# Kernel optimization log

Hardware: AMD Instinct MI355X
Metric: run time of the kernel (lower is better)

## Reference

```python
"""Hybrid decoder block with parallel gated token mixers and adaLN conditioning.

Inputs: x (BATCH, SEQ, D_MODEL) float32 residual stream, c (BATCH, D_MODEL) float32
per-sequence conditioning vector, plus per-layer parameters stacked on a leading
DEPTH axis. Output: (BATCH, SEQ, D_MODEL).

Per layer:
  mod = Linear(silu(c)) -> shift1, scale1, gate1, shift2, scale2, gate2
  h   = RMSNorm(x) * (1 + scale1) + shift1
  [u_ssm | cB | cC | cx | g_ssm | g_conv] = h @ W_in   (single combined input projection)
  y_ssm  = GLU(Re(C state) + D u)   with S5 MIMO complex-diagonal state per 16-channel group
  y_conv = cB * causal_depthwise_conv3(cC * cx)
  m = sigmoid(g_ssm) * (y_ssm @ P_ssm) + sigmoid(g_conv) * (y_conv @ P_conv)
  x = x + gate1 * (m @ W_out)
  x = x + gate2 * SquaredReLU-MLP(RMSNorm(x) * (1 + scale2) + shift2)
Final RMSNorm.
"""
import math
import jax, jax.numpy as jnp
from jax import lax

D_MODEL = 1024
BATCH = 32
SEQ = 2048
DEPTH = 1

D_SSM = D_MODEL // 2
SSM_GROUP = 16
N_SSM_GROUPS = D_SSM // SSM_GROUP
SSM_STATE = 64
D_CONV = D_MODEL // 2
CONV_WIDTH = 3
D_FF = 4 * D_MODEL
N_BRANCH = 2
N_MOD = 6
RMS_EPS = 1e-6
DT_MIN = 1e-3
DT_MAX = 1e-1
IN_COLS = D_SSM + 3 * D_CONV + N_BRANCH * D_MODEL


def rmsnorm(x, g):
    xf = x.astype(jnp.float32)
    y = xf * lax.rsqrt(jnp.mean(xf * xf, axis=-1, keepdims=True) + RMS_EPS)
    return (y * g.astype(jnp.float32)).astype(x.dtype)


def modulate(h, shift, scale):
    return h * (1 + scale[:, None, :]) + shift[:, None, :]


def s5_mimo(u, lam_re, lam_im, log_dt, b_re, b_im, c_re, c_im, d_skip):
    """u (B,L,G,H) -> (B,L,G,H). Per group g: complex diagonal state of size P,
    zero-order-hold discretisation, causal linear recurrence via associative scan."""
    f32 = jnp.float32
    n_len = u.shape[1]
    u32 = u.astype(f32)
    lam = lax.complex(lam_re.astype(f32), lam_im.astype(f32))
    dt = jnp.exp(log_dt.astype(f32))[:, None]
    lam_bar = jnp.exp(lam * dt)
    b = lax.complex(b_re.astype(f32), b_im.astype(f32))
    b_bar = ((lam_bar - 1) / lam)[..., None] * b
    bu = jnp.einsum('blgh,gph->blgp', u32.astype(jnp.complex64), b_bar)
    a = jnp.broadcast_to(lam_bar[None, None], (1, n_len) + lam_bar.shape)

    def combine(e1, e2):
        a1, s1 = e1
        a2, s2 = e2
        return a1 * a2, a2 * s1 + s2

    _, states = lax.associative_scan(combine, (a, bu), axis=1)
    c = lax.complex(c_re.astype(f32), c_im.astype(f32))
    y = jnp.real(jnp.einsum('blgp,ghp->blgh', states, c))
    y = y + d_skip.astype(f32) * u32
    return y.astype(u.dtype)


def short_gated_conv(cx, cb, cc, conv_w):
    """y = B * conv_w3(C * x), depthwise causal width-3 conv over positions. (B,L,Dc)"""
    v = cc * cx
    w = conv_w.astype(v.dtype)[:, None, :]
    y = lax.conv_general_dilated(
        v, w, window_strides=(1,), padding=[(CONV_WIDTH - 1, 0)],
        dimension_numbers=('NWC', 'WIO', 'NWC'), feature_group_count=D_CONV)
    return cb * y


def setup_inputs(seed: int = 0) -> dict:
    key = jax.random.key(seed)
    ks = jax.random.split(key, 24)
    f32 = jnp.float32
    G, H, P = N_SSM_GROUPS, SSM_GROUP, SSM_STATE

    def nrm(k, shape, scale):
        return jax.random.normal(k, shape, f32) * scale

    x = jax.random.normal(ks[0], (BATCH, SEQ, D_MODEL), f32)
    c = jax.random.normal(ks[1], (BATCH, D_MODEL), f32)
    norm1_g = 1.0 + nrm(ks[2], (DEPTH, D_MODEL), 0.02)
    norm2_g = 1.0 + nrm(ks[3], (DEPTH, D_MODEL), 0.02)
    w_ada = nrm(ks[4], (DEPTH, D_MODEL, N_MOD * D_MODEL), 0.5 * D_MODEL ** -0.5)
    b_ada = nrm(ks[5], (DEPTH, N_MOD * D_MODEL), 0.01)
    w_in = nrm(ks[6], (DEPTH, D_MODEL, IN_COLS), D_MODEL ** -0.5)
    lam_re = -0.5 + nrm(ks[7], (DEPTH, G, P), 0.02)
    lam_im = math.pi * jnp.arange(P, dtype=f32)[None, None, :] + nrm(ks[8], (DEPTH, G, P), 0.02)
    log_dt = jax.random.uniform(ks[9], (DEPTH, G), f32, math.log(DT_MIN), math.log(DT_MAX))
    b_re = nrm(ks[10], (DEPTH, G, P, H), (2 * H) ** -0.5)
    b_im = nrm(ks[11], (DEPTH, G, P, H), (2 * H) ** -0.5)
    c_re = nrm(ks[12], (DEPTH, G, H, P), P ** -0.5)
    c_im = nrm(ks[13], (DEPTH, G, H, P), P ** -0.5)
    d_skip = nrm(ks[14], (DEPTH, D_SSM), 1.0)
    w_glu = nrm(ks[15], (DEPTH, D_SSM, D_SSM), D_SSM ** -0.5)
    b_glu = nrm(ks[16], (DEPTH, D_SSM), 0.01)
    conv_w = nrm(ks[17], (DEPTH, CONV_WIDTH, D_CONV), CONV_WIDTH ** -0.5)
    w_proj_ssm = nrm(ks[18], (DEPTH, D_SSM, D_MODEL), D_SSM ** -0.5)
    w_proj_conv = nrm(ks[19], (DEPTH, D_CONV, D_MODEL), D_CONV ** -0.5)
    w_out = nrm(ks[20], (DEPTH, D_MODEL, D_MODEL), D_MODEL ** -0.5)
    w_ff1 = nrm(ks[21], (DEPTH, D_MODEL, D_FF), D_MODEL ** -0.5)
    w_ff2 = nrm(ks[22], (DEPTH, D_FF, D_MODEL), D_FF ** -0.5)
    final_g = 1.0 + nrm(ks[23], (D_MODEL,), 0.02)
    return {"x": x, "c": c, "norm1_g": norm1_g, "norm2_g": norm2_g,
            "w_ada": w_ada, "b_ada": b_ada, "w_in": w_in,
            "lam_re": lam_re, "lam_im": lam_im, "log_dt": log_dt,
            "b_re": b_re, "b_im": b_im, "c_re": c_re, "c_im": c_im,
            "d_skip": d_skip, "w_glu": w_glu, "b_glu": b_glu, "conv_w": conv_w,
            "w_proj_ssm": w_proj_ssm, "w_proj_conv": w_proj_conv, "w_out": w_out,
            "w_ff1": w_ff1, "w_ff2": w_ff2, "final_g": final_g}


def reference(x, c, norm1_g, norm2_g, w_ada, b_ada, w_in, lam_re, lam_im, log_dt,
              b_re, b_im, c_re, c_im, d_skip, w_glu, b_glu, conv_w,
              w_proj_ssm, w_proj_conv, w_out, w_ff1, w_ff2, final_g):
    n_b, n_len, _ = x.shape
    split_at = [D_SSM, D_SSM + D_CONV, D_SSM + 2 * D_CONV, D_SSM + 3 * D_CONV,
                D_SSM + 3 * D_CONV + D_MODEL]
    c_act = jax.nn.silu(c)
    for l in range(DEPTH):
        mod = c_act @ w_ada[l] + b_ada[l]
        sh1, sc1, g1, sh2, sc2, g2 = jnp.split(mod, N_MOD, axis=-1)

        h = modulate(rmsnorm(x, norm1_g[l]), sh1, sc1)
        p = h @ w_in[l]
        u_s, cb, cc, cx, gate_s, gate_c = jnp.split(p, split_at, axis=-1)

        u_g = u_s.reshape(n_b, n_len, N_SSM_GROUPS, SSM_GROUP)
        y_s = s5_mimo(u_g, lam_re[l], lam_im[l], log_dt[l], b_re[l], b_im[l],
                      c_re[l], c_im[l], d_skip[l].reshape(N_SSM_GROUPS, SSM_GROUP))
        y_s = jax.nn.gelu(y_s.reshape(n_b, n_len, D_SSM))
        y_s = y_s * jax.nn.sigmoid(y_s @ w_glu[l] + b_glu[l])

        y_c = short_gated_conv(cx, cb, cc, conv_w[l])

        merged = (jax.nn.sigmoid(gate_s) * (y_s @ w_proj_ssm[l])
                  + jax.nn.sigmoid(gate_c) * (y_c @ w_proj_conv[l]))
        x = x + g1[:, None, :] * (merged @ w_out[l])

        h2 = modulate(rmsnorm(x, norm2_g[l]), sh2, sc2)
        f = jnp.square(jax.nn.relu(h2 @ w_ff1[l])) @ w_ff2[l]
        x = x + g2[:, None, :] * f
    return rmsnorm(x, final_g)
```

## Files before the change

### kernel.hip

```cpp
#include <hip/hip_runtime.h>
#include <cstdio>
#include <cstdint>

#define LAS __attribute__((address_space(3)))
#define GAS __attribute__((address_space(1)))
typedef unsigned short bf16_t;
typedef short bf16x8 __attribute__((ext_vector_type(8)));
typedef float f32x4 __attribute__((ext_vector_type(4)));
typedef float f32x2 __attribute__((ext_vector_type(2)));
typedef unsigned u32x4 __attribute__((ext_vector_type(4)));
typedef unsigned u32x2 __attribute__((ext_vector_type(2)));

#ifndef MK_N_LAUNCHES
#define MK_N_LAUNCHES 1
#endif
#ifndef XP_MODE
#define XP_MODE 4
#endif
#ifndef REP_MASK
#define REP_MASK 0
#endif

constexpr int D = 1024, BATCH = 32, SEQ = 2048, M = BATCH * SEQ, NPANEL = M / 256;
constexpr int DS = 512, DC = 512, DFF = 4096, INC = 4096, NMOD = 6;
constexpr int NG = 32, NH = 16, NP = 64, CT = 16, NCH = SEQ / CT;
constexpr float RMS_EPS = 1e-6f;

constexpr size_t MiB = 1u << 20;
constexpr size_t WS_CTL = 0, CTL_ZERO_BYTES = 1 * MiB;
constexpr size_t WS_MOD = 1 * MiB;
constexpr size_t WS_WIN = 2 * MiB;
constexpr size_t WS_WGLU = 10 * MiB;
constexpr size_t WS_PSSM = 11 * MiB;
constexpr size_t WS_PCONV = 12 * MiB;
constexpr size_t WS_WOUT = 13 * MiB;
constexpr size_t WS_W1 = 15 * MiB;
constexpr size_t WS_W2 = 23 * MiB;
constexpr size_t WS_BT1 = 31 * MiB;
constexpr size_t WS_BT2 = 33 * MiB;
constexpr size_t WS_L16 = 41 * MiB;
constexpr size_t WS_HN = 48 * MiB;
constexpr size_t WS_U = 176 * MiB;
constexpr size_t WS_CB = 240 * MiB;
constexpr size_t WS_V = 304 * MiB;
constexpr size_t WS_YG = 368 * MiB;
constexpr size_t WS_PANEL = 432 * MiB;
constexpr size_t PANEL_BYTES = 2 * MiB, PL_GS = 0, PL_GC = 512 * 1024, PL_MG = 1024 * 1024, PL_YS = 1536 * 1024, PL_YC = 1792 * 1024;
constexpr size_t WS_END = 944 * MiB;
constexpr int CW_TMO = 0, CW_BAR = 4096;

constexpr int RING_BYTES = 131072;
constexpr int MISC_OFF = 143360;
constexpr int LDS_BYTES = 147456;
constexpr int SSM_SOFF = 65536;
constexpr int NWAVES = 8;

#define RLX_AGENT __ATOMIC_RELAXED, __HIP_MEMORY_SCOPE_AGENT
#define LDS_WAIT() asm volatile("s_waitcnt lgkmcnt(0)" ::: "memory")
#define VM_WAIT() asm volatile("s_waitcnt vmcnt(0)" ::: "memory")

__device__ __forceinline__ unsigned f2bf(float f) { unsigned u = __builtin_bit_cast(unsigned, f); return (u + 0x7fffu + ((u >> 16) & 1u)) >> 16; }
__device__ __forceinline__ unsigned pk2(float lo, float hi) { return f2bf(lo) | (f2bf(hi) << 16); }
__device__ __forceinline__ unsigned cvt_pk_bf16(float lo, float hi) { unsigned r; asm volatile("v_cvt_pk_bf16_f32 %0, %1, %2" : "=v"(r) : "v"(lo), "v"(hi)); return r; }
__device__ __forceinline__ float bf_lo(unsigned w) { return __uint_as_float(w << 16); }
__device__ __forceinline__ float bf_hi(unsigned w) { return __uint_as_float(w & 0xffff0000u); }
__device__ __forceinline__ float fsigmoid(float v) { return __builtin_amdgcn_rcpf(1.0f + __expf(-v)); }
__device__ __forceinline__ float gelu_tanh(float v) { const float u = 0.7978845608028654f * (v + 0.044715f * v * v * v); return v * __builtin_amdgcn_rcpf(1.0f + __expf(-2.0f * u)); }
__device__ __forceinline__ float wave_sum(float v) {
#pragma unroll
    for (int o = 1; o < 64; o <<= 1) v += __shfl_xor(v, o);
    return v;
}

namespace pg8 {
constexpr int BM = 256, BK = 64, HALF = 128, HTB = HALF * BK * 2, STAGE_BYTES = 8 * HTB;
__device__ __forceinline__ int lds_byte(int r, int c) { const int st = (r >> 4) * 2 + (c >> 5), rr = r & 15, cc = c & 31, ob = rr * 64 + cc * 2; return st * 1024 + (ob ^ (((ob >> 9) & 1) << 5)); }
__device__ __forceinline__ void stage_rc(int b, int& R, int& C) { const int st = b / 1024, sb = b % 1024, swz = sb ^ (((sb >> 9) & 1) << 5); R = (st >> 1) * 16 + swz / 64; C = (st & 1) * 32 + (swz % 64) / 2; }
__device__ __forceinline__ int perm32(int rho) { const int n = rho >> 4, i = rho & 15; return 8 * (i >> 2) + 4 * n + (i & 3); }

struct UnitD { const char* A; const char* B; int pm; int pn; int part; int pad; };

template <class Epi, class Sched, bool ALIGN_EPI, bool SP2>
__device__ __forceinline__ void gemm_phase(LAS unsigned char* lds, const int K, const Sched& S, const Epi& E) {
    int tid_ = threadIdx.x; asm volatile("" : "+v"(tid_));
    const int tid = tid_, wid = __builtin_amdgcn_readfirstlane(tid >> 6), lane = tid & 63, wr = wid >> 2, wc = wid & 3, fr = lane & 15, fq = lane >> 4;
    const int nt = K / BK;
    unsigned voffA[2], voffB[2];
#pragma unroll
    for (int i = 0; i < 2; ++i) { int R, C; stage_rc(tid * 16 + i * 8192, R, C); const int Rb = Epi::PERM ? ((R & ~31) + perm32(R & 31)) : R;
        voffA[i] = (unsigned)(R * K + C) * 2u; voffB[i] = (unsigned)(Rb * K + C) * 2u; }
    const size_t kstep = (size_t)(BK * 2);
    const size_t hstep = (size_t)HALF * K * 2;
    const unsigned ldsw = (unsigned)wid * 1024u;
    const int aoff = lds_byte(wr * 64 + fr, fq * 8), boff = lds_byte(wc * 32 + fr, fq * 8);
#define PG8_SA(b, h) (((b) * 2 + (h)) * HTB)
#define PG8_SB(b, h) ((4 + (b) * 2 + (h)) * HTB)
#define PG8_STAGE(bufoff, gbase, voff) do { _Pragma("unroll") for (int _i = 0; _i < 2; ++_i) \
        __builtin_amdgcn_global_load_lds((const unsigned*)((const char*)(gbase) + (voff)[_i]), (LAS unsigned*)(lds + (bufoff) + ldsw + _i * 8192), 16, 0, 0); } while (0)
#define PG8_LDA(dst, b, h) do { _Pragma("unroll") for (int m = 0; m < 4; ++m) _Pragma("unroll") for (int k = 0; k < 2; ++k) dst[m][k] = *(const LAS bf16x8*)(lds + PG8_SA(b, h) + aoff + m * 2048 + k * 1024); } while (0)
#define PG8_LDB(dst, b, h) do { _Pragma("unroll") for (int n = 0; n < 2; ++n) _Pragma("unroll") for (int k = 0; k < 2; ++k) dst[n][k] = *(const LAS bf16x8*)(lds + PG8_SB(b, h) + boff + n * 2048 + k * 1024); } while (0)
#define PG8_MMA(ai, bj, At, Bt) do { __builtin_amdgcn_s_setprio(1); _Pragma("unroll") for (int m = 0; m < 4; ++m) _Pragma("unroll") for (int n = 0; n < 2; ++n) _Pragma("unroll") for (int k = 0; k < 2; ++k) \
        acc[ai][bj][m][n] = __builtin_amdgcn_mfma_f32_16x16x32_bf16(Bt[n][k], At[m][k], acc[ai][bj][m][n], 0, 0, 0); __builtin_amdgcn_s_setprio(0); } while (0)
#define PG8_WAIT_V(n) asm volatile("s_waitcnt vmcnt(" #n ")" ::: "memory")
#define PG8_WAIT_L(n) asm volatile("s_waitcnt lgkmcnt(" #n ")" ::: "memory")
#define PG8_BAR __builtin_amdgcn_s_barrier()
#define PG8_SCHED __builtin_amdgcn_sched_barrier(0)
    UnitD cur, nxt; int ui = 0;
    if (!S.next(0, cur)) return;
    f32x4 acc[2][2][4][2];
#pragma unroll
    for (int a = 0; a < 2; ++a)
#pragma unroll
        for (int b = 0; b < 2; ++b)
#pragma unroll
            for (int m = 0; m < 4; ++m)
#pragma unroll
                for (int n = 0; n < 2; ++n) acc[a][b][m][n] = (f32x4){0.f, 0.f, 0.f, 0.f};
    bf16x8 At[4][2], B0[2][2], B1[2][2];
    const char* cA = cur.A; const char* cB = cur.B;
    if constexpr (SP2) {
        PG8_STAGE(PG8_SB(0, 0), cB, voffB); PG8_STAGE(PG8_SB(0, 1), cB + hstep, voffB); PG8_STAGE(PG8_SA(0, 0), cA, voffA); PG8_STAGE(PG8_SA(0, 1), cA + hstep, voffA);
        if (wr == 1) PG8_BAR;
        PG8_WAIT_V(2); PG8_BAR;
        PG8_STAGE(PG8_SB(1, 0), cB + kstep, voffB); PG8_STAGE(PG8_SA(1, 0), cA + kstep, voffA); PG8_STAGE(PG8_SB(1, 1), cB + hstep + kstep, voffB);
        PG8_WAIT_V(6); PG8_BAR;
    } else {
        PG8_STAGE(PG8_SB(0, 0), cB, voffB); PG8_STAGE(PG8_SA(0, 0), cA, voffA); PG8_STAGE(PG8_SB(0, 1), cB + hstep, voffB); PG8_STAGE(PG8_SA(0, 1), cA + hstep, voffA);
        if (wr == 1) PG8_BAR;
        PG8_WAIT_V(4); PG8_BAR;
        PG8_STAGE(PG8_SB(1, 0), cB + kstep, voffB); PG8_STAGE(PG8_SA(1, 0), cA + kstep, voffA); PG8_STAGE(PG8_SB(1, 1), cB + hstep + kstep, voffB);
        PG8_WAIT_V(6); PG8_BAR;
    }
    for (;;) {
        const bool has_next = S.next(ui + 1, nxt);
        const char* nA = has_next ? nxt.A : cA; const char* nB = has_next ? nxt.B : cB;
        for (int t = 0; t < nt; t += 2) {
            const bool last = (t == nt - 2);
            const char* a1 = cA + (size_t)(t + 1) * kstep;
            const char* a2 = last ? nA : cA + (size_t)(t + 2) * kstep; const char* b2 = last ? nB : cB + (size_t)(t + 2) * kstep;
            const char* a3 = a2 + kstep; const char* b3 = b2 + kstep;
            if constexpr (SP2) {
            PG8_LDB(B0, 0, 0); PG8_LDB(B1, 0, 1); PG8_SCHED; PG8_LDA(At, 0, 0); PG8_STAGE(PG8_SA(1, 1), a1 + hstep, voffA);
            PG8_WAIT_V(8); PG8_WAIT_L(0); PG8_BAR; PG8_MMA(0, 0, At, B0); PG8_MMA(0, 1, At, B1); PG8_BAR; PG8_SCHED;
            PG8_LDA(At, 0, 1); PG8_STAGE(PG8_SB(0, 0), b2, voffB); PG8_STAGE(PG8_SB(0, 1), b2 + hstep, voffB); PG8_STAGE(PG8_SA(0, 0), a2, voffA);
            PG8_WAIT_V(8); PG8_WAIT_L(0); PG8_BAR; PG8_MMA(1, 0, At, B0); PG8_MMA(1, 1, At, B1); PG8_BAR; PG8_SCHED;
            PG8_LDB(B0, 1, 0); PG8_LDB(B1, 1, 1); PG8_SCHED; PG8_LDA(At, 1, 0); PG8_STAGE(PG8_SA(0, 1), a2 + hstep, voffA);
            PG8_WAIT_V(8); PG8_WAIT_L(0); PG8_BAR; PG8_MMA(0, 0, At, B0); PG8_MMA(0, 1, At, B1); PG8_BAR; PG8_SCHED;
            PG8_LDA(At, 1, 1); PG8_STAGE(PG8_SB(1, 0), b3, voffB); PG8_STAGE(PG8_SB(1, 1), b3 + hstep, voffB); PG8_STAGE(PG8_SA(1, 0), a3, voffA);
            PG8_WAIT_V(8); PG8_WAIT_L(0); PG8_BAR; PG8_MMA(1, 0, At, B0); PG8_MMA(1, 1, At, B1); PG8_BAR; PG8_SCHED;
            } else {
            PG8_LDB(B0, 0, 0); PG8_SCHED; PG8_LDA(At, 0, 0); PG8_STAGE(PG8_SA(1, 1), a1 + hstep, voffA);
            PG8_WAIT_L(8); PG8_BAR; PG8_WAIT_L(0); PG8_MMA(0, 0, At, B0); PG8_BAR; PG8_SCHED;
            PG8_LDB(B1, 0, 1); PG8_STAGE(PG8_SB(0, 0), b2, voffB);
            PG8_BAR; PG8_WAIT_L(0); PG8_MMA(0, 1, At, B1); PG8_BAR;
            PG8_LDA(At, 0, 1); PG8_STAGE(PG8_SA(0, 0), a2, voffA);
            PG8_BAR; PG8_WAIT_L(0); PG8_MMA(1, 0, At, B0); PG8_BAR; PG8_SCHED;
            PG8_STAGE(PG8_SB(0, 1), b2 + hstep, voffB);
            PG8_WAIT_V(6); PG8_BAR; PG8_MMA(1, 1, At, B1); PG8_BAR;
            PG8_LDB(B0, 1, 0); PG8_SCHED; PG8_LDA(At, 1, 0); PG8_STAGE(PG8_SA(0, 1), a2 + hstep, voffA);
            PG8_WAIT_L(8); PG8_BAR; PG8_WAIT_L(0); PG8_MMA(0, 0, At, B0); PG8_BAR; PG8_SCHED;
            PG8_LDB(B1, 1, 1); PG8_STAGE(PG8_SB(1, 0), b3, voffB);
            PG8_BAR; PG8_WAIT_L(0); PG8_MMA(0, 1, At, B1); PG8_BAR;
            PG8_LDA(At, 1, 1); PG8_STAGE(PG8_SA(1, 0), a3, voffA);
            PG8_BAR; PG8_WAIT_L(0); PG8_MMA(1, 0, At, B0); PG8_BAR; PG8_SCHED;
            PG8_STAGE(PG8_SB(1, 1), b3 + hstep, voffB);
            PG8_WAIT_V(6); PG8_BAR; PG8_MMA(1, 1, At, B1); PG8_BAR;
            }
        }
        if constexpr (ALIGN_EPI) { if (wr == 0) PG8_BAR; }
        const bool zero = E(acc, cur, wr, wc, fr, fq);
        if (!has_next) break;
        if (zero) {
#pragma unroll
        for (int a = 0; a < 2; ++a)
#pragma unroll
            for (int b = 0; b < 2; ++b)
#pragma unroll
                for (int m = 0; m < 4; ++m)
#pragma unroll
                    for (int n = 0; n < 2; ++n) acc[a][b][m][n] = (f32x4){0.f, 0.f, 0.f, 0.f};
        }
        cur = nxt; cA = nA; cB = nB; ++ui;
        if constexpr (ALIGN_EPI) { if (wr == 1) PG8_BAR; }
    }
    PG8_WAIT_V(0);
    if constexpr (!ALIGN_EPI) { if (wr == 0) PG8_BAR; }
    PG8_BAR;
#undef PG8_SA
#undef PG8_SB
#undef PG8_STAGE
#undef PG8_LDA
#undef PG8_LDB
#undef PG8_MMA
#undef PG8_WAIT_V
#undef PG8_WAIT_L
#undef PG8_BAR
#undef PG8_SCHED
}
}
using pg8::UnitD;

struct SchedGrp {
    const char* A0; const char* A1; const char* B0; const char* B1; size_t astep, bstep; int NT, nparts, vcu, G;
    __device__ __forceinline__ bool next(int i, UnitD& u) const {
        const int part = nparts == 2 ? (i & 1) : 0, j = nparts == 2 ? (i >> 1) : i;
        int pm, pn;
        if (G == 256) {
            const int x32 = vcu & ~31, l = vcu & 31;
            if (NT == 2) { if (j >= 2) return false; pm = x32 + 16 * j + (l >> 1); pn = l & 1; }
            else { const int ntg = NT >> 2; if (j >= NT) return false; pm = x32 + 8 * (j / ntg) + (l >> 2); pn = 4 * (j % ntg) + (l & 3); }
        } else { const long id = (long)j * G + vcu; if (id >= (long)NPANEL * NT) return false; pm = (int)(id / NT); pn = (int)(id % NT); }
        u.A = (part ? A1 : A0) + (size_t)pm * astep; u.B = (part ? B1 : B0) + (size_t)pn * bstep; u.pm = pm; u.pn = pn; u.part = part; u.pad = 0; return true;
    }
};

#define EPI_ROWS for (int ai = 0; ai < 2; ++ai) _Pragma("unroll") for (int m = 0; m < 4; ++m)
#define PANEL_PTR(pm, off) ((bf16_t*)(panels + (size_t)(pm) * PANEL_BYTES + (off)))
struct EpiIn { static constexpr bool PERM = true;
    bf16_t* U; bf16_t* CB; bf16_t* V; unsigned char* panels;
    __device__ __forceinline__ bool operator()(f32x4 (&acc)[2][2][4][2], const UnitD& u, int wr, int wc, int fr, int fq) const {
        asm volatile("" : "+v"(fr), "+v"(fq));
        const int pn = u.pn, cb8 = wc * 32 + 8 * fq, row0 = u.pm * 256;
        if (pn < 2) {
#pragma unroll
            EPI_ROWS { const int rowl = ai * 128 + wr * 64 + m * 16 + fr;
#pragma unroll
                for (int bj = 0; bj < 2; ++bj) { const int c = pn * 256 + bj * 128 + cb8; const f32x4 v0 = acc[ai][bj][m][0], v1 = acc[ai][bj][m][1];
                    u32x4 w; w.x = cvt_pk_bf16(v0[0], v0[1]); w.y = cvt_pk_bf16(v0[2], v0[3]); w.z = cvt_pk_bf16(v1[0], v1[1]); w.w = cvt_pk_bf16(v1[2], v1[3]);
                    *(u32x4*)(U + ((size_t)(c >> 4) * M + (size_t)(row0 + rowl)) * 16 + (c & 15)) = w; } }
        } else if (pn < 4) {
#pragma unroll
            EPI_ROWS { const int rowl = ai * 128 + wr * 64 + m * 16 + fr;
#pragma unroll
                for (int bj = 0; bj < 2; ++bj) { const int c = (pn - 2) * 256 + bj * 128 + cb8; const f32x4 v0 = acc[ai][bj][m][0], v1 = acc[ai][bj][m][1];
                    u32x4 w; w.x = cvt_pk_bf16(v0[0], v0[1]); w.y = cvt_pk_bf16(v0[2], v0[3]); w.z = cvt_pk_bf16(v1[0], v1[1]); w.w = cvt_pk_bf16(v1[2], v1[3]);
                    *(u32x4*)(CB + (size_t)(row0 + rowl) * DC + c) = w; } }
        } else if (pn < 8) {
#pragma unroll
            EPI_ROWS { const int rowl = ai * 128 + wr * 64 + m * 16 + fr; const int c = (pn - 4) * 128 + cb8;
                const f32x4 v0 = acc[ai][0][m][0] * acc[ai][1][m][0], v1 = acc[ai][0][m][1] * acc[ai][1][m][1];
                u32x4 w; w.x = cvt_pk_bf16(v0[0], v0[1]); w.y = cvt_pk_bf16(v0[2], v0[3]); w.z = cvt_pk_bf16(v1[0], v1[1]); w.w = cvt_pk_bf16(v1[2], v1[3]);
                *(u32x4*)(V + (size_t)(row0 + rowl) * DC + c) = w; }
        } else {
            bf16_t* dst = PANEL_PTR(u.pm, pn < 12 ? PL_GS : PL_GC); const float lo = pn < 12 ? 0.f : 1e-9f;
#pragma unroll
            EPI_ROWS { const int rowl = ai * 128 + wr * 64 + m * 16 + fr;
#pragma unroll
                for (int bj = 0; bj < 2; ++bj) { const int c = ((pn - 8) & 3) * 256 + bj * 128 + cb8; f32x4 v0 = acc[ai][bj][m][0], v1 = acc[ai][bj][m][1];
#pragma unroll
                    for (int j = 0; j < 4; ++j) { v0[j] = fmaxf(fsigmoid(v0[j]), lo); v1[j] = fmaxf(fsigmoid(v1[j]), lo); }
                    u32x4 w; w.x = cvt_pk_bf16(v0[0], v0[1]); w.y = cvt_pk_bf16(v0[2], v0[3]); w.z = cvt_pk_bf16(v1[0], v1[1]); w.w = cvt_pk_bf16(v1[2], v1[3]);
                    *(u32x4*)(dst + (size_t)rowl * D + c) = w; } }
        }
        return true;
    }
};
struct EpiGlu { static constexpr bool PERM = true;
    const bf16_t* YG; const float* bglu; unsigned char* panels;
    __device__ __forceinline__ bool operator()(f32x4 (&acc)[2][2][4][2], const UnitD& u, int wr, int wc, int fr, int fq) const {
        asm volatile("" : "+v"(fr), "+v"(fq));
        const int cb8 = wc * 32 + 8 * fq, row0 = u.pm * 256; bf16_t* YS = PANEL_PTR(u.pm, PL_YS);
#pragma unroll
        for (int bj = 0; bj < 2; ++bj) { const int c = u.pn * 256 + bj * 128 + cb8; const f32x4 b0 = *(const f32x4*)(bglu + c), b1 = *(const f32x4*)(bglu + c + 4);
#pragma unroll
            EPI_ROWS { const int rowl = ai * 128 + wr * 64 + m * 16 + fr;
                const u32x4 y = *(const u32x4*)(YG + (size_t)(row0 + rowl) * DS + c); const f32x4 z0 = acc[ai][bj][m][0] + b0, z1 = acc[ai][bj][m][1] + b1;
                u32x4 w; w.x = cvt_pk_bf16(bf_lo(y.x) * fsigmoid(z0[0]), bf_hi(y.x) * fsigmoid(z0[1])); w.y = cvt_pk_bf16(bf_lo(y.y) * fsigmoid(z0[2]), bf_hi(y.y) * fsigmoid(z0[3]));
                w.z = cvt_pk_bf16(bf_lo(y.z) * fsigmoid(z1[0]), bf_hi(y.z) * fsigmoid(z1[1])); w.w = cvt_pk_bf16(bf_lo(y.w) * fsigmoid(z1[2]), bf_hi(y.w) * fsigmoid(z1[3]));
                *(u32x4*)(YS + (size_t)rowl * DS + c) = w; } }
        return true;
    }
};
struct EpiMerge { static constexpr bool PERM = true;
    unsigned char* panels;
    __device__ __forceinline__ bool operator()(f32x4 (&acc)[2][2][4][2], const UnitD& u, int wr, int wc, int fr, int fq) const {
        asm volatile("" : "+v"(fr), "+v"(fq));
        const int cb8 = wc * 32 + 8 * fq; const bf16_t* GS = PANEL_PTR(u.pm, PL_GS); const bf16_t* GC = PANEL_PTR(u.pm, PL_GC); bf16_t* MG = PANEL_PTR(u.pm, PL_MG);
        if (u.part == 0) {
#pragma unroll
            EPI_ROWS { const int rowl = ai * 128 + wr * 64 + m * 16 + fr;
#pragma unroll
                for (int bj = 0; bj < 2; ++bj) { const int c = u.pn * 256 + bj * 128 + cb8;
                    const u32x4 a = *(const u32x4*)(GS + (size_t)rowl * D + c), b = *(const u32x4*)(GC + (size_t)rowl * D + c);
                    f32x4 r0, r1;
                    r0[0] = bf_lo(a.x) * __builtin_amdgcn_rcpf(bf_lo(b.x)); r0[1] = bf_hi(a.x) * __builtin_amdgcn_rcpf(bf_hi(b.x)); r0[2] = bf_lo(a.y) * __builtin_amdgcn_rcpf(bf_lo(b.y)); r0[3] = bf_hi(a.y) * __builtin_amdgcn_rcpf(bf_hi(b.y));
                    r1[0] = bf_lo(a.z) * __builtin_amdgcn_rcpf(bf_lo(b.z)); r1[1] = bf_hi(a.z) * __builtin_amdgcn_rcpf(bf_hi(b.z)); r1[2] = bf_lo(a.w) * __builtin_amdgcn_rcpf(bf_lo(b.w)); r1[3] = bf_hi(a.w) * __builtin_amdgcn_rcpf(bf_hi(b.w));
                    acc[ai][bj][m][0] *= r0; acc[ai][bj][m][1] *= r1; } }
            return false;
        }
#pragma unroll
        EPI_ROWS { const int rowl = ai * 128 + wr * 64 + m * 16 + fr;
#pragma unroll
            for (int bj = 0; bj < 2; ++bj) { const int c = u.pn * 256 + bj * 128 + cb8; const u32x4 b = *(const u32x4*)(GC + (size_t)rowl * D + c);
                const f32x4 v0 = acc[ai][bj][m][0], v1 = acc[ai][bj][m][1];
                u32x4 w; w.x = cvt_pk_bf16(v0[0] * bf_lo(b.x), v0[1] * bf_hi(b.x)); w.y = cvt_pk_bf16(v0[2] * bf_lo(b.y), v0[3] * bf_hi(b.y));
                w.z = cvt_pk_bf16(v1[0] * bf_lo(b.z), v1[1] * bf_hi(b.z)); w.w = cvt_pk_bf16(v1[2] * bf_lo(b.w), v1[3] * bf_hi(b.w));
                *(u32x4*)(MG + (size_t)rowl * D + c) = w; } }
        return true;
    }
};
struct EpiRes { static constexpr bool PERM = false;
    const float* base; const float* mod; float* out; int goff; int zero_gate;
    __device__ __forceinline__ bool operator()(f32x4 (&acc)[2][2][4][2], const UnitD& u, int wr, int wc, int fr, int fq) const {
        asm volatile("" : "+v"(fr), "+v"(fq));
        const int col0 = u.pn * 256 + wc * 32 + 4 * fq; const float* gate = mod + (size_t)(u.pm >> 3) * (NMOD * D) + goff;
        const float* bp = base + (size_t)u.pm * 256 * D; float* op = out + (size_t)u.pm * 256 * D;
        f32x4 gv[2][2];
#pragma unroll
        for (int bj = 0; bj < 2; ++bj)
#pragma unroll
            for (int n = 0; n < 2; ++n) { gv[bj][n] = *(const f32x4*)(gate + col0 + bj * 128 + n * 16); if (zero_gate) gv[bj][n] = (f32x4){0.f, 0.f, 0.f, 0.f}; }
#pragma unroll
        EPI_ROWS { const size_t off = (size_t)(ai * 128 + wr * 64 + m * 16 + fr) * D + col0;
#pragma unroll
            for (int bj = 0; bj < 2; ++bj)
#pragma unroll
                for (int n = 0; n < 2; ++n) { const f32x4 bs = *(const f32x4*)(bp + off + bj * 128 + n * 16); *(f32x4*)(op + off + bj * 128 + n * 16) = bs + gv[bj][n] * acc[ai][bj][m][n]; }
            asm volatile("" ::: "memory"); }
        return true;
    }
};
struct EpiRelu2 { static constexpr bool PERM = true;
    unsigned char* panels;
    __device__ __forceinline__ bool operator()(f32x4 (&acc)[2][2][4][2], const UnitD& u, int wr, int wc, int fr, int fq) const {
        asm volatile("" : "+v"(fr), "+v"(fq));
        const int cb8 = wc * 32 + 8 * fq; bf16_t* HID = PANEL_PTR(u.pm, 0);
#pragma unroll
        EPI_ROWS { const int rowl = ai * 128 + wr * 64 + m * 16 + fr;
#pragma unroll
            for (int bj = 0; bj < 2; ++bj) { const int c = u.pn * 256 + bj * 128 + cb8; f32x4 v0 = acc[ai][bj][m][0], v1 = acc[ai][bj][m][1];
#pragma unroll
                for (int j = 0; j < 4; ++j) { const float a = fmaxf(v0[j], 0.f), b = fmaxf(v1[j], 0.f); v0[j] = a * a; v1[j] = b * b; }
                u32x4 w; w.x = cvt_pk_bf16(v0[0], v0[1]); w.y = cvt_pk_bf16(v0[2], v0[3]); w.z = cvt_pk_bf16(v1[0], v1[1]); w.w = cvt_pk_bf16(v1[2], v1[3]);
                *(u32x4*)(HID + (size_t)rowl * DFF + c) = w; } }
        return true;
    }
};

#define XB_TMO      128
#define XB_XCNT(j)  (256  + 64 * (j))
#define XB_XSUB(j)  (1280 + 64 * (j))
#define XB_XGEN(j)  (2304 + 64 * (j))
#define XB_TOP      3328
#define XB_TOPGEN   3392
#define XCD_BAR_WORDS 3456
#define XB_SPIN_CAP (1u << 18)
__device__ __forceinline__ unsigned xb_ld(unsigned* p)              { return __hip_atomic_load(p, __ATOMIC_RELAXED, __HIP_MEMORY_SCOPE_AGENT); }
__device__ __forceinline__ unsigned xb_add(unsigned* p, unsigned v) { return __hip_atomic_fetch_add(p, v, __ATOMIC_RELAXED, __HIP_MEMORY_SCOPE_AGENT); }
__device__ __forceinline__ unsigned xb_xcc_id() { return (unsigned)__builtin_amdgcn_s_getreg((3 << 11) | 20) & 0xFu; }
#define XB_SPIN(cond, bar) do { unsigned _sp = 0; while (cond) { __builtin_amdgcn_s_sleep(1); \
    if ((++_sp & 255u) == 0u) { if (xb_ld(&(bar)[XB_TMO])) break; if (_sp > XB_SPIN_CAP) { atomicAdd(&(bar)[XB_TMO], 1u); break; } } } } while (0)
struct XcdBarrier { unsigned* bar; unsigned x; volatile LAS unsigned* st; };
__device__ __forceinline__ XcdBarrier xcd_barrier_post(unsigned* bar, volatile LAS unsigned* st) {
    XcdBarrier b; b.bar = bar; b.x = xb_xcc_id(); b.st = st;
    if (threadIdx.x == 0) (void)xb_add(&bar[XB_XCNT(b.x)], 1u);
    return b;
}
__device__ __forceinline__ void xcd_barrier_complete(unsigned* bar, unsigned x, unsigned& nloc, unsigned& nx) {
    const unsigned G = gridDim.x * gridDim.y * gridDim.z;
    unsigned sum, cnt, mine, sp = 0u;
    for (;;) {
        sum = 0u; cnt = 0u; mine = 0u;
#pragma unroll
        for (unsigned j = 0; j < 16; ++j) { const unsigned c = xb_ld(&bar[XB_XCNT(j)]); sum += c; cnt += (c > 0u) ? 1u : 0u; mine = (j == x) ? c : mine; }
        if (sum == G) break;
        __builtin_amdgcn_s_sleep(1);
        if ((++sp & 255u) == 0u) { if (xb_ld(&bar[XB_TMO])) break; if (sp > XB_SPIN_CAP) { atomicAdd(&bar[XB_TMO], 1u); break; } }
    }
    nloc = mine > 0u ? mine : 1u; nx = cnt > 0u ? cnt : 1u;
}
__device__ __forceinline__ void xcd_barrier(const XcdBarrier& b) {
    asm volatile("s_waitcnt vmcnt(0)" ::: "memory");
    __syncthreads();
    if (threadIdx.x == 0) {
        unsigned* bar = b.bar;
        __builtin_amdgcn_s_waitcnt(0);
        unsigned nloc = b.st[0], nx = b.st[1];
        if (nloc == 0u) { xcd_barrier_complete(bar, b.x, nloc, nx); b.st[0] = nloc; b.st[1] = nx; }
        const unsigned old = xb_add(&bar[XB_XSUB(b.x)], 1u);
        const unsigned gen = old / nloc;
        if (old + 1u == (gen + 1u) * nloc) {
            __builtin_amdgcn_fence(__ATOMIC_RELEASE, "agent");
            asm volatile("s_waitcnt vmcnt(0)" ::: "memory");
            const unsigned og = xb_add(&bar[XB_TOP], 1u);
            const unsigned tg = og / nx;
            if (og + 1u == (tg + 1u) * nx) xb_add(&bar[XB_TOPGEN], 1u);
            else XB_SPIN(xb_ld(&bar[XB_TOPGEN]) == tg, bar);
            __builtin_amdgcn_fence(__ATOMIC_ACQUIRE, "agent");
            xb_add(&bar[XB_XGEN(b.x)], 1u);
            asm volatile("s_waitcnt vmcnt(0)" ::: "memory");
        } else {
            XB_SPIN(xb_ld(&bar[XB_XGEN(b.x)]) == gen, bar);
            __builtin_amdgcn_fence(__ATOMIC_ACQUIRE, "agent");
            asm volatile("s_waitcnt vmcnt(0)" ::: "memory");
        }
    }
    __syncthreads();
}

__device__ __forceinline__ void transpose_item(const float* W, int K, int N, bf16_t* WT, int k0, int ns0, int nd0, LAS float* scr, int lane) {
#pragma unroll 8
    for (int i = 0; i < 32; ++i) { const int kk = 2 * i + (lane >> 5); scr[kk * 33 + (lane & 31)] = W[(size_t)(k0 + kk) * N + ns0 + (lane & 31)]; }
    LDS_WAIT(); asm volatile("" ::: "memory");
    const int c = lane & 7;
#pragma unroll
    for (int j = 0; j < 4; ++j) { const int n = (lane >> 3) + 8 * j; const LAS float* s = scr + (8 * c) * 33 + n;
        u32x4 o; o.x = pk2(s[0 * 33], s[1 * 33]); o.y = pk2(s[2 * 33], s[3 * 33]); o.z = pk2(s[4 * 33], s[5 * 33]); o.w = pk2(s[6 * 33], s[7 * 33]);
        *(u32x4*)(WT + (size_t)(nd0 + n) * K + k0 + 8 * c) = o; }
    LDS_WAIT(); asm volatile("" ::: "memory");
}
__device__ __forceinline__ int map_in(int nd) {
    if (nd < 1024 || nd >= 2048) return nd;
    const int t = (nd - 1024) >> 8, i = (nd - 1024) & 255;
    return i < 128 ? 1024 + 128 * t + i : 1536 + 128 * t + (i - 128);
}

__device__ __forceinline__ void mod_item(LAS unsigned char* lds, int cg, const float* c, const float* w_ada, const float* b_ada, float* mod, int tid, int wave, int lane) {
    LAS float* cact = (LAS float*)lds;
    for (int i = tid; i < BATCH * D; i += 512) { const float v = c[i]; cact[i] = v * __builtin_amdgcn_rcpf(1.0f + __expf(-v)); }
    __syncthreads();
    float acc[32];
#pragma unroll
    for (int b = 0; b < 32; ++b) acc[b] = 0.f;
    const float* wp = w_ada + (size_t)(wave * 128) * (NMOD * D) + cg * 64 + lane;
    for (int k4 = 0; k4 < 32; ++k4) {
        const float w0 = wp[(size_t)(4 * k4 + 0) * (NMOD * D)], w1 = wp[(size_t)(4 * k4 + 1) * (NMOD * D)], w2 = wp[(size_t)(4 * k4 + 2) * (NMOD * D)], w3 = wp[(size_t)(4 * k4 + 3) * (NMOD * D)];
#pragma unroll
        for (int b = 0; b < 32; ++b) { const f32x4 cv = *(const LAS f32x4*)(cact + b * D + wave * 128 + 4 * k4); acc[b] += cv[0] * w0 + cv[1] * w1 + cv[2] * w2 + cv[3] * w3; }
    }
    __syncthreads();
    LAS float* part = (LAS float*)lds;
#pragma unroll
    for (int b = 0; b < 32; ++b) part[(wave * 32 + b) * 64 + lane] = acc[b];
    __syncthreads();
#pragma unroll
    for (int i = 0; i < 4; ++i) { const int o = tid + 512 * i, b = o >> 6, col = o & 63; float s = 0.f;
#pragma unroll
        for (int w = 0; w < 8; ++w) s += part[(w * 32 + b) * 64 + col];
        mod[b * (NMOD * D) + cg * 64 + col] = s + b_ada[cg * 64 + col]; }
    __syncthreads();
}

__device__ __forceinline__ void ssm_mats_item(LAS unsigned char* lds, int g, const float* lam_re, const float* lam_im, const float* log_dt, const float* b_re, const float* b_im,
                                              const float* c_re, const float* c_im, const float* d_skip, bf16_t* Bt1, bf16_t* Bt2, float* lam16, int tid) {
    LAS float* pwr = (LAS float*)lds; LAS float* pwi = pwr + 17 * 64;
    LAS float* bbr = pwi + 17 * 64;   LAS float* bbi = bbr + 1024;
    LAS float* ccr = bbi + 1024;      LAS float* cci = ccr + 1024;
    LAS float* km = cci + 1024;
    LAS float* dsk = km + 4096;
    const float dt = expf(log_dt[g]);
    for (int i = tid; i < 17 * 64; i += 512) { const int tau = i >> 6, p = i & 63; const float lr = lam_re[g * NP + p], li = lam_im[g * NP + p];
        const float e = expf((float)tau * lr * dt), ang = (float)tau * li * dt; pwr[i] = e * cosf(ang); pwi[i] = e * sinf(ang); }
    for (int i = tid; i < 1024; i += 512) { const int p = i >> 4, h = i & 15; const float lr = lam_re[g * NP + p], li = lam_im[g * NP + p];
        const float a = lr * dt, th = li * dt, em1 = expm1f(a), ct = cosf(th), st = sinf(th), sh = sinf(0.5f * th);
        const float nr = em1 * ct - 2.f * sh * sh, ni = (em1 + 1.f) * st;
        const float den = lr * lr + li * li, qr = (nr * lr + ni * li) / den, qi = (ni * lr - nr * li) / den;
        const float br = b_re[(g * NP + p) * NH + h], bi = b_im[(g * NP + p) * NH + h];
        bbr[i] = qr * br - qi * bi; bbi[i] = qr * bi + qi * br; }
    for (int i = tid; i < 1024; i += 512) { ccr[i] = c_re[g * 1024 + i]; cci[i] = c_im[g * 1024 + i]; }
    if (tid < 16) dsk[tid] = d_skip[g * NH + tid];
    __syncthreads();
    for (int i = tid; i < 4096; i += 512) { const int tau = i >> 8, h = (i >> 4) & 15, hp = i & 15; float s = 0.f;
        for (int p = 0; p < 64; ++p) { const float cr = ccr[h * 64 + p], ci = cci[h * 64 + p], pr = pwr[tau * 64 + p], pi = pwi[tau * 64 + p];
            const float xr = cr * pr - ci * pi, xi = cr * pi + ci * pr; s += xr * bbr[p * 16 + hp] - xi * bbi[p * 16 + hp]; }
        km[i] = s; }
    __syncthreads();
    bf16_t* B2g = Bt2 + (size_t)g * 256 * 512; bf16_t* B1g = Bt1 + (size_t)g * 128 * 256;
    for (int i = tid; i < 256 * 32; i += 512) { const int n = i >> 5, k8 = i & 31, j = n >> 4, h = n & 15, jp = k8 >> 1, hp0 = (k8 & 1) * 8; float v[8];
#pragma unroll
        for (int e = 0; e < 8; ++e) { float x = 0.f; if (j >= jp) { x = km[((j - jp) * 16 + h) * 16 + hp0 + e]; if (j == jp && h == hp0 + e) x += dsk[h]; } v[e] = x; }
        u32x4 o; o.x = pk2(v[0], v[1]); o.y = pk2(v[2], v[3]); o.z = pk2(v[4], v[5]); o.w = pk2(v[6], v[7]);
        *(u32x4*)(B2g + (size_t)n * 512 + k8 * 8) = o; }
    for (int i = tid; i < 256 * 64; i += 512) { const int n = i >> 6, p = i & 63, j = n >> 4, h = n & 15;
        const float cr = ccr[h * 64 + p], ci = cci[h * 64 + p], pr = pwr[(j + 1) * 64 + p], pi = pwi[(j + 1) * 64 + p];
        const float xr = cr * pr - ci * pi, xi = cr * pi + ci * pr; const unsigned a = f2bf(xr), b = f2bf(-xi);
        u32x2 o; o.x = a | (a << 16); o.y = b | (b << 16);
        *(u32x2*)(B2g + (size_t)n * 512 + 256 + 4 * p) = o; }
    for (int i = tid; i < 128 * 32; i += 512) { const int n = i >> 5, k8 = i & 31, p = n >> 1, im = n & 1, jp = k8 >> 1, hp0 = (k8 & 1) * 8; float v[8];
        const float pr = pwr[(15 - jp) * 64 + p], pi = pwi[(15 - jp) * 64 + p];
#pragma unroll
        for (int e = 0; e < 8; ++e) { const float br = bbr[p * 16 + hp0 + e], bi = bbi[p * 16 + hp0 + e]; v[e] = im ? (pr * bi + pi * br) : (pr * br - pi * bi); }
        u32x4 o; o.x = pk2(v[0], v[1]); o.y = pk2(v[2], v[3]); o.z = pk2(v[4], v[5]); o.w = pk2(v[6], v[7]);
        *(u32x4*)(B1g + (size_t)n * 256 + k8 * 8) = o; }
    if (tid < 64) { lam16[(g * 64 + tid) * 2] = pwr[16 * 64 + tid]; lam16[(g * 64 + tid) * 2 + 1] = pwi[16 * 64 + tid]; }
    __syncthreads();
}

__device__ __forceinline__ void norm_mod_rows(const float* src, const float* gvec, const float* shift, const float* scale, bf16_t* dst, int wave, int lane) {
    asm volatile("" : "+v"(lane));
    f32x4 gs[4], sh[4];
#pragma unroll
    for (int j = 0; j < 4; ++j) { const int col = 4 * lane + 256 * j; const f32x4 g = *(const f32x4*)(gvec + col), sc = *(const f32x4*)(scale + col); gs[j] = g * (sc + 1.0f); sh[j] = *(const f32x4*)(shift + col); }
    for (int r = wave; r < 256; r += NWAVES) {
        const f32x4* xr = (const f32x4*)(src + (size_t)r * D) + lane; f32x4 v[4]; float s = 0.f;
#pragma unroll
        for (int j = 0; j < 4; ++j) { v[j] = xr[64 * j]; s += (v[j][0] * v[j][0] + v[j][1] * v[j][1]) + (v[j][2] * v[j][2] + v[j][3] * v[j][3]); }
        const float rstd = rsqrtf(wave_sum(s) * (1.f / D) + RMS_EPS);
        unsigned long long* o8 = (unsigned long long*)(dst + (size_t)r * D) + lane;
#pragma unroll
        for (int j = 0; j < 4; ++j) { const f32x4 y = v[j] * rstd * gs[j] + sh[j]; o8[64 * j] = (unsigned long long)cvt_pk_bf16(y[0], y[1]) | ((unsigned long long)cvt_pk_bf16(y[2], y[3]) << 32); }
    }
}
__device__ __forceinline__ void final_norm_rows(float* io, const float* gvec, int wave, int lane) {
    asm volatile("" : "+v"(lane));
    f32x4 g[4];
#pragma unroll
    for (int j = 0; j < 4; ++j) g[j] = *(const f32x4*)(gvec + 4 * lane + 256 * j);
    for (int r = wave; r < 256; r += NWAVES) {
        f32x4* xr = (f32x4*)(io + (size_t)r * D) + lane; f32x4 v[4]; float s = 0.f;
#pragma unroll
        for (int j = 0; j < 4; ++j) { v[j] = xr[64 * j]; s += (v[j][0] * v[j][0] + v[j][1] * v[j][1]) + (v[j][2] * v[j][2] + v[j][3] * v[j][3]); }
        const float rstd = rsqrtf(wave_sum(s) * (1.f / D) + RMS_EPS);
#pragma unroll
        for (int j = 0; j < 4; ++j) xr[64 * j] = v[j] * rstd * g[j];
    }
}
__device__ __forceinline__ void conv_panel(const bf16_t* CB, const bf16_t* V, const float* conv_w, bf16_t* YC, int pm, int tid) {
    asm volatile("" : "+v"(tid));
    const int cp = tid & 63, rg = tid >> 6, c0 = cp * 8, r0 = rg * 32, t0 = (pm & 7) * 256 + r0;
    float w[3][8];
#pragma unroll
    for (int k = 0; k < 3; ++k)
#pragma unroll
        for (int e = 0; e < 8; ++e) w[k][e] = conv_w[k * DC + c0 + e];
    const bf16_t* vp = V + ((size_t)pm * 256 + r0) * DC + c0; const bf16_t* cbp = CB + ((size_t)pm * 256 + r0) * DC + c0;
    u32x4 vm2 = (u32x4){0u, 0u, 0u, 0u}, vm1 = (u32x4){0u, 0u, 0u, 0u};
    if (t0 >= 2) { vm2 = *(const u32x4*)(vp - 2 * DC); vm1 = *(const u32x4*)(vp - DC); }
    for (int r = 0; r < 32; ++r) {
        const u32x4 v0 = *(const u32x4*)(vp + (size_t)r * DC), cb = *(const u32x4*)(cbp + (size_t)r * DC);
        float y[8];
#pragma unroll
        for (int q = 0; q < 4; ++q) {
            y[2 * q]     = bf_lo(cb[q]) * (w[0][2 * q] * bf_lo(vm2[q]) + w[1][2 * q] * bf_lo(vm1[q]) + w[2][2 * q] * bf_lo(v0[q]));
            y[2 * q + 1] = bf_hi(cb[q]) * (w[0][2 * q + 1] * bf_hi(vm2[q]) + w[1][2 * q + 1] * bf_hi(vm1[q]) + w[2][2 * q + 1] * bf_hi(v0[q]));
        }
        u32x4 o; o.x = cvt_pk_bf16(y[0], y[1]); o.y = cvt_pk_bf16(y[2], y[3]); o.z = cvt_pk_bf16(y[4], y[5]); o.w = cvt_pk_bf16(y[6], y[7]);
        *(u32x4*)(YC + (size_t)(r0 + r) * DC + c0) = o;
        vm2 = vm1; vm1 = v0;
    }
}

__device__ __forceinline__ void ssm_phase(LAS unsigned char* lds, const bf16_t* U, const bf16_t* Bt1, const bf16_t* Bt2, const float* lam16, bf16_t* YG, int vcu, int G, int tid, int wave, int lane) {
    asm volatile("" : "+v"(tid), "+v"(lane));
    const int fr = lane & 15, fq = lane >> 4;
    for (int it0 = vcu * 4; it0 < NG * BATCH; it0 += 4 * G) {
        const int g = it0 >> 5;
        bf16x8 b1f[8], b2f[2][16];
        const bf16_t* B1g = Bt1 + (size_t)g * 128 * 256; const bf16_t* B2g = Bt2 + (size_t)g * 256 * 512;
#pragma unroll
        for (int kk = 0; kk < 8; ++kk) b1f[kk] = *(const bf16x8*)(B1g + (size_t)(16 * wave + fr) * 256 + 32 * kk + 8 * fq);
#pragma unroll
        for (int nt = 0; nt < 2; ++nt)
#pragma unroll
            for (int kk = 0; kk < 16; ++kk) b2f[nt][kk] = *(const bf16x8*)(B2g + (size_t)(16 * (2 * wave + nt) + fr) * 512 + 32 * kk + 8 * fq);
        const float l16r = lam16[(g * 64 + lane) * 2], l16i = lam16[(g * 64 + lane) * 2 + 1];
        if (tid < 128) ((LAS unsigned*)(lds + SSM_SOFF))[tid] = 0u;
#pragma unroll 1
        for (int i = 0; i < 4; ++i) {
            const int b = (it0 & 31) + i;
            const bf16_t* Ub = U + ((size_t)g * M + (size_t)b * SEQ) * 16;
#pragma unroll
            for (int q = 0; q < 8; ++q) { const int piece = tid + 512 * q, row = piece >> 5, slot = piece & 31; const u32x4 val = *(const u32x4*)(Ub + (size_t)piece * 8);
                *(LAS u32x4*)(lds + row * 512 + ((slot ^ (row & 15)) << 4)) = val; }
            __syncthreads();
#pragma unroll 1
            for (int r = 0; r < 8; ++r) { f32x4 acc = (f32x4){0.f, 0.f, 0.f, 0.f}; const int row = 16 * r + fr;
#pragma unroll
                for (int kk = 0; kk < 8; ++kk) { const bf16x8 af = *(const LAS bf16x8*)(lds + row * 512 + (((4 * kk + fq) ^ fr) << 4)); acc = __builtin_amdgcn_mfma_f32_16x16x32_bf16(b1f[kk], af, acc, 0, 0, 0); }
                const int rho = row + 1; *(LAS f32x4*)(lds + SSM_SOFF + rho * 512 + (((4 * wave + fq) ^ (rho & 15)) << 4)) = acc; }
            __syncthreads();
            if (wave == 0) { float sr = 0.f, si = 0.f;
#pragma unroll 8
                for (int c = 0; c < NCH; ++c) { const int rho = c + 1; LAS f32x2* ap = (LAS f32x2*)(lds + SSM_SOFF + rho * 512 + (((lane >> 1) ^ (rho & 15)) << 4) + (lane & 1) * 8);
                    const f32x2 v = *ap; const float nr = l16r * sr - l16i * si + v[0], ni = l16r * si + l16i * sr + v[1]; sr = nr; si = ni;
                    const unsigned rh = f2bf(sr), ih = f2bf(si); const unsigned rl = f2bf(sr - __uint_as_float(rh << 16)), il = f2bf(si - __uint_as_float(ih << 16));
                    u32x2 o; o.x = rh | (rl << 16); o.y = ih | (il << 16); *(LAS u32x2*)ap = o; } }
            __syncthreads();
#pragma unroll 1
            for (int r = 0; r < 8; ++r) { f32x4 a0 = (f32x4){0.f, 0.f, 0.f, 0.f}, a1 = a0; const int row = 16 * r + fr;
#pragma unroll
                for (int kk = 0; kk < 8; ++kk) { const bf16x8 af = *(const LAS bf16x8*)(lds + row * 512 + (((4 * kk + fq) ^ fr) << 4));
                    a0 = __builtin_amdgcn_mfma_f32_16x16x32_bf16(b2f[0][kk], af, a0, 0, 0, 0); a1 = __builtin_amdgcn_mfma_f32_16x16x32_bf16(b2f[1][kk], af, a1, 0, 0, 0); }
#pragma unroll
                for (int kk = 0; kk < 8; ++kk) { const bf16x8 af = *(const LAS bf16x8*)(lds + SSM_SOFF + row * 512 + (((4 * kk + fq) ^ (row & 15)) << 4));
                    a0 = __builtin_amdgcn_mfma_f32_16x16x32_bf16(b2f[0][8 + kk], af, a0, 0, 0, 0); a1 = __builtin_amdgcn_mfma_f32_16x16x32_bf16(b2f[1][8 + kk], af, a1, 0, 0, 0); }
                const size_t tok = (size_t)b * SEQ + 16 * row + 2 * wave;
                u32x2 o0, o1; o0.x = cvt_pk_bf16(gelu_tanh(a0[0]), gelu_tanh(a0[1])); o0.y = cvt_pk_bf16(gelu_tanh(a0[2]), gelu_tanh(a0[3]));
                o1.x = cvt_pk_bf16(gelu_tanh(a1[0]), gelu_tanh(a1[1])); o1.y = cvt_pk_bf16(gelu_tanh(a1[2]), gelu_tanh(a1[3]));
                *(u32x2*)(YG + tok * DS + g * 16 + 4 * fq) = o0; *(u32x2*)(YG + (tok + 1) * DS + g * 16 + 4 * fq) = o1; }
            __syncthreads();
        }
    }
}

constexpr int NPHASE = 11;
struct Args { const float* in[24]; float* out; unsigned char* ws; int ph_lo, ph_hi, li, pad; };
__global__ void __launch_bounds__(NWAVES * 64, 2) mega_fwd(Args args) {
    extern __shared__ __attribute__((aligned(16))) unsigned char lds_raw[];
    LAS unsigned char* lds = (LAS unsigned char*)lds_raw;
    volatile LAS unsigned* MISC = (volatile LAS unsigned*)(lds + MISC_OFF);
    const int tid = threadIdx.x, lane = tid & 63, wave = __builtin_amdgcn_readfirstlane(tid >> 6);
    const int G = gridDim.x; const int bx = blockIdx.x; const int vcu = (G % 8 == 0) ? (bx % 8) * (G / 8) + bx / 8 : bx;
    unsigned char* ws = args.ws;
    unsigned* ctl = (unsigned*)(ws + WS_CTL);
    const float* x = args.in[0]; const float* cvec = args.in[1]; const float* norm1_g = args.in[2]; const float* norm2_g = args.in[3];
    const float* w_ada = args.in[4]; const float* b_ada = args.in[5]; const float* w_in = args.in[6];
    const float* lam_re = args.in[7]; const float* lam_im = args.in[8]; const float* log_dt = args.in[9];
    const float* b_re = args.in[10]; const float* b_im = args.in[11]; const float* c_re = args.in[12]; const float* c_im = args.in[13];
    const float* d_skip = args.in[14]; const float* w_glu = args.in[15]; const float* b_glu = args.in[16]; const float* conv_w = args.in[17];
    const float* w_proj_ssm = args.in[18]; const float* w_proj_conv = args.in[19]; const float* w_out = args.in[20];
    const float* w_ff1 = args.in[21]; const float* w_ff2 = args.in[22]; const float* final_g = args.in[23];
    float* out = args.out;
    float* mod = (float*)(ws + WS_MOD);
    bf16_t* WinT = (bf16_t*)(ws + WS_WIN); bf16_t* WgluT = (bf16_t*)(ws + WS_WGLU); bf16_t* PssmT = (bf16_t*)(ws + WS_PSSM); bf16_t* PconvT = (bf16_t*)(ws + WS_PCONV);
    bf16_t* WoutT = (bf16_t*)(ws + WS_WOUT); bf16_t* W1T = (bf16_t*)(ws + WS_W1); bf16_t* W2T = (bf16_t*)(ws + WS_W2);
    bf16_t* Bt1 = (bf16_t*)(ws + WS_BT1); bf16_t* Bt2 = (bf16_t*)(ws + WS_BT2); float* lam16 = (float*)(ws + WS_L16);
    bf16_t* HN = (bf16_t*)(ws + WS_HN); bf16_t* Ub = (bf16_t*)(ws + WS_U); bf16_t* CBb = (bf16_t*)(ws + WS_CB); bf16_t* Vb = (bf16_t*)(ws + WS_V); bf16_t* YGb = (bf16_t*)(ws + WS_YG);
    unsigned char* panels = ws + WS_PANEL;

    if (tid < 32) MISC[tid] = 0u;
    __syncthreads();
    XcdBarrier bar; bar.bar = ctl + CW_BAR; bar.x = 0; bar.st = nullptr;
    if (MK_N_LAUNCHES == 1) bar = xcd_barrier_post(ctl + CW_BAR, MISC + 8);
    const int lo = args.ph_lo, hi = args.ph_hi;
#define IN(k) (lo <= (k) && (k) < hi)
#define BOTH(k) (IN(k) && IN((k) + 1))
#define NREP(k) (((REP_MASK >> (k)) & 1) ? 2 : 1)
#define SEAM(k) do { if (BOTH(k)) xcd_barrier(bar); } while (0)

    if (IN(0)) {
#pragma unroll 1
      for (int rep = 0; rep < NREP(0); ++rep) {
        for (int it = vcu; it < 128; it += G) {
            if (it < 96) mod_item(lds, it, cvec, w_ada, b_ada, mod, tid, wave, lane);
            else ssm_mats_item(lds, it - 96, lam_re, lam_im, log_dt, b_re, b_im, c_re, c_im, d_skip, Bt1, Bt2, lam16, tid);
        }
        {
            LAS float* scr = (LAS float*)(lds + wave * 16384);
            int gw, NGW; if (G > 128) { gw = (vcu - 128) * NWAVES + wave; NGW = (G - 128) * NWAVES; } else { gw = vcu * NWAVES + wave; NGW = G * NWAVES; }
            constexpr int I_IN = (D / 64) * (INC / 32), I_GLU = (DS / 64) * (DS / 32), I_PS = (DS / 64) * (D / 32), I_PC = I_PS, I_OUT = (D / 64) * (D / 32), I_1 = (D / 64) * (DFF / 32), I_2 = (DFF / 64) * (D / 32);
            constexpr int NITEMS = I_IN + I_GLU + I_PS + I_PC + I_OUT + I_1 + I_2;
            if (gw >= 0) for (int it = gw; it < NITEMS; it += NGW) {
                int r = it;
                if (r < I_IN) { const int nb = r % (INC / 32), kb = r / (INC / 32); transpose_item(w_in, D, INC, WinT, 64 * kb, map_in(32 * nb), 32 * nb, scr, lane); continue; } r -= I_IN;
                if (r < I_GLU) { const int nb = r % (DS / 32), kb = r / (DS / 32); transpose_item(w_glu, DS, DS, WgluT, 64 * kb, 32 * nb, 32 * nb, scr, lane); continue; } r -= I_GLU;
                if (r < I_PS) { const int nb = r % (D / 32), kb = r / (D / 32); transpose_item(w_proj_ssm, DS, D, PssmT, 64 * kb, 32 * nb, 32 * nb, scr, lane); continue; } r -= I_PS;
                if (r < I_PC) { const int nb = r % (D / 32), kb = r / (D / 32); transpose_item(w_proj_conv, DC, D, PconvT, 64 * kb, 32 * nb, 32 * nb, scr, lane); continue; } r -= I_PC;
                if (r < I_OUT) { const int nb = r % (D / 32), kb = r / (D / 32); transpose_item(w_out, D, D, WoutT, 64 * kb, 32 * nb, 32 * nb, scr, lane); continue; } r -= I_OUT;
                if (r < I_1) { const int nb = r % (DFF / 32), kb = r / (DFF / 32); transpose_item(w_ff1, D, DFF, W1T, 64 * kb, 32 * nb, 32 * nb, scr, lane); continue; } r -= I_1;
                { const int nb = r % (D / 32), kb = r / (D / 32); transpose_item(w_ff2, DFF, D, W2T, 64 * kb, 32 * nb, 32 * nb, scr, lane); }
            }
        }
        __syncthreads();
      }
      SEAM(0);
    }
    if (IN(1)) {
#pragma unroll 1
      for (int rep = 0; rep < NREP(1); ++rep)
        for (int pm = vcu; pm < NPANEL; pm += G) { const float* modb = mod + (size_t)(pm >> 3) * (NMOD * D);
            norm_mod_rows(x + (size_t)pm * 256 * D, norm1_g, modb + 0 * D, modb + 1 * D, HN + (size_t)pm * 256 * D, wave, lane); }
      SEAM(1);
    }
    if (IN(2)) {
#pragma unroll 1
      for (int rep = 0; rep < NREP(2); ++rep) {
        SchedGrp S{(const char*)HN, (const char*)HN, (const char*)WinT, (const char*)WinT, (size_t)256 * D * 2, (size_t)256 * D * 2, INC / 256, 1, vcu, G};
        EpiIn E{Ub, CBb, Vb, panels};
        pg8::gemm_phase<EpiIn, SchedGrp, true, true>(lds, D, S, E);
      }
      SEAM(2);
    }
    if (IN(3)) {
#pragma unroll 1
      for (int rep = 0; rep < NREP(3); ++rep) {
        for (int pm = vcu; pm < NPANEL; pm += G) conv_panel(CBb, Vb, conv_w, PANEL_PTR(pm, PL_YC), pm, tid);
        ssm_phase(lds, Ub, Bt1, Bt2, lam16, YGb, vcu, G, tid, wave, lane);
      }
      SEAM(3);
    }
    if (IN(4)) {
#pragma unroll 1
      for (int rep = 0; rep < NREP(4); ++rep) {
        SchedGrp S{(const char*)YGb, (const char*)YGb, (const char*)WgluT, (const char*)WgluT, (size_t)256 * DS * 2, (size_t)256 * DS * 2, DS / 256, 1, vcu, G};
        EpiGlu E{YGb, b_glu, panels};
        pg8::gemm_phase<EpiGlu, SchedGrp, true, true>(lds, DS, S, E);
      }
      SEAM(4);
    }
    if (IN(5)) {
#pragma unroll 1
      for (int rep = 0; rep < NREP(5); ++rep) {
        SchedGrp S{(const char*)(panels + PL_YS), (const char*)(panels + PL_YC), (const char*)PssmT, (const char*)PconvT, PANEL_BYTES, (size_t)256 * DS * 2, D / 256, 2, vcu, G};
        EpiMerge E{panels};
        pg8::gemm_phase<EpiMerge, SchedGrp, true, true>(lds, DS, S, E);
      }
      SEAM(5);
    }
    if (IN(6)) {
#pragma unroll 1
      for (int rep = 0; rep < NREP(6); ++rep) {
        SchedGrp S{(const char*)(panels + PL_MG), (const char*)(panels + PL_MG), (const char*)WoutT, (const char*)WoutT, PANEL_BYTES, (size_t)256 * D * 2, D / 256, 1, vcu, G};
        EpiRes E{x, mod, out, 2 * D, 0};
        pg8::gemm_phase<EpiRes, SchedGrp, true, true>(lds, D, S, E);
      }
      SEAM(6);
    }
    if (IN(7)) {
#pragma unroll 1
      for (int rep = 0; rep < NREP(7); ++rep)
        for (int pm = vcu; pm < NPANEL; pm += G) { const float* modb = mod + (size_t)(pm >> 3) * (NMOD * D);
            norm_mod_rows(out + (size_t)pm * 256 * D, norm2_g, modb + 3 * D, modb + 4 * D, HN + (size_t)pm * 256 * D, wave, lane); }
      SEAM(7);
    }
    if (IN(8)) {
#pragma unroll 1
      for (int rep = 0; rep < NREP(8); ++rep) {
        SchedGrp S{(const char*)HN, (const char*)HN, (const char*)W1T, (const char*)W1T, (size_t)256 * D * 2, (size_t)256 * D * 2, DFF / 256, 1, vcu, G};
        EpiRelu2 E{panels};
        pg8::gemm_phase<EpiRelu2, SchedGrp, true, true>(lds, D, S, E);
      }
      SEAM(8);
    }
    if (IN(9)) {
#pragma unroll 1
      for (int rep = 0; rep < NREP(9); ++rep) {
        SchedGrp S{(const char*)panels, (const char*)panels, (const char*)W2T, (const char*)W2T, PANEL_BYTES, (size_t)256 * DFF * 2, D / 256, 1, vcu, G};
        EpiRes E{out, mod, out, 5 * D, (NREP(9) == 2 && rep == 0) ? 1 : 0};
        pg8::gemm_phase<EpiRes, SchedGrp, true, true>(lds, DFF, S, E);
      }
      SEAM(9);
    }
    if (IN(10)) {
        for (int pm = vcu; pm < NPANEL; pm += G) final_norm_rows(out + (size_t)pm * 256 * D, final_g, wave, lane);
    }
#undef IN
#undef BOTH
#undef NREP
#undef SEAM
}

extern "C" void kernel_launch(void* const* d_in, const int* in_sizes, int n_in, void* d_out, int out_size, void* d_ws, size_t ws_size, hipStream_t stream) {
    static int grid = 0;
    if (grid == 0) {
        if (n_in != 24 || in_sizes[0] != M * D || out_size != M * D || ws_size < WS_END) { fprintf(stderr, "kernel_launch: unexpected shapes (n_in %d, in0 %d, out %d, ws %zu); nothing launched\n", n_in, n_in > 0 ? in_sizes[0] : -1, out_size, ws_size); grid = -1; return; }
        int dev = 0, cus = 0, per_cu = 0;
        if (hipGetDevice(&dev) != hipSuccess || hipDeviceGetAttribute(&cus, hipDeviceAttributeMultiprocessorCount, dev) != hipSuccess) { fprintf(stderr, "kernel_launch: device query failed\n"); grid = -1; return; }
        if (hipFuncSetAttribute((const void*)mega_fwd, hipFuncAttributeMaxDynamicSharedMemorySize, LDS_BYTES) != hipSuccess) { fprintf(stderr, "kernel_launch: hipFuncSetAttribute failed\n"); grid = -1; return; }
        if (hipOccupancyMaxActiveBlocksPerMultiprocessor(&per_cu, (const void*)mega_fwd, NWAVES * 64, LDS_BYTES) != hipSuccess || per_cu < 1) { fprintf(stderr, "kernel_launch: occupancy query reports %d workgroups per CU\n", per_cu); (void)hipGetLastError(); grid = -1; return; }
        grid = cus;
        if (grid > NPANEL) grid = NPANEL;
    }
    if (grid < 0) return;
    if (hipMemsetAsync((char*)d_ws + WS_CTL, 0, CTL_ZERO_BYTES, stream) != hipSuccess) { fprintf(stderr, "kernel_launch: memset failed\n"); return; }
    Args a{};
    for (int i = 0; i < 24; ++i) a.in[i] = (const float*)d_in[i];
    a.out = (float*)d_out; a.ws = (unsigned char*)d_ws;
    for (int li = 0; li < MK_N_LAUNCHES; ++li) {
        if (MK_N_LAUNCHES == 1) { a.ph_lo = 0; a.ph_hi = NPHASE; } else { a.ph_lo = li; a.ph_hi = li + 1; }
        a.li = li;
        hipLaunchKernelGGL(mega_fwd, dim3(grid), dim3(NWAVES * 64), LDS_BYTES, stream, a);
        const hipError_t le = hipPeekAtLastError();
        if (le != hipSuccess) { fprintf(stderr, "kernel_launch: launch %d failed: %s\n", li, hipGetErrorName(le)); break; }
    }
}
```

Before: 2.308 ms.

## Fuse second RMSNorm into out-projection epilogue and pipeline GEMM epilogues

Removes the separate norm2 pass by computing row sums of squares in the W_out epilogue and folding the adaLN shift/scale into an FF1 bias (C2) and a per-row scale, with FF1 consuming the unnormalised residual. Also software-pipelines the GLU and merge epilogue loads, reworks the gate epilogue to store a ratio and sigmoid directly, moves the adaLN mod projection to f32 MFMA, and adds tunable tile grouping and K-rotation knobs. This saves a full read/write of the residual and HN buffers, but adds reduction state and precision risk from the algebraic refactoring of the normalisation.

```diff
diff --git a/kernel.hip b/kernel.hip
--- a/kernel.hip
+++ b/kernel.hip
@@ -7,6 +7,7 @@
 typedef unsigned short bf16_t;
 typedef short bf16x8 __attribute__((ext_vector_type(8)));
 typedef float f32x4 __attribute__((ext_vector_type(4)));
+typedef float f32x16 __attribute__((ext_vector_type(16)));
 typedef float f32x2 __attribute__((ext_vector_type(2)));
 typedef unsigned u32x4 __attribute__((ext_vector_type(4)));
 typedef unsigned u32x2 __attribute__((ext_vector_type(2)));
@@ -16,6 +17,31 @@
 #endif
 #ifndef XP_MODE
 #define XP_MODE 4
+#endif
+#ifndef GP16
+#define GP16 8
+#endif
+#ifndef XP_GP
+#define XP_GP 8
+#endif
+#ifndef KROT
+#define KROT(v) 0
+#endif
+#ifndef XP_K
+#define XP_K 0
+#endif
+#define XP_KROT(v) (XP_K == 1 ? 2 * ((v) >> 5) : XP_K == 2 ? 2 * ((v) & 7) : XP_K == 3 ? 2 * (((v) >> 2) & 7) : 0)
+#ifndef XP_A
+#define XP_A 0
+#endif
+#ifndef PG_ALIGN
+#define PG_ALIGN true
+#endif
+#ifndef PG_SP2
+#define PG_SP2 true
+#endif
+#ifndef EPI_REP
+#define EPI_REP 0
 #endif
 #ifndef REP_MASK
 #define REP_MASK 0
@@ -39,6 +65,9 @@
 constexpr size_t WS_BT1 = 31 * MiB;
 constexpr size_t WS_BT2 = 33 * MiB;
 constexpr size_t WS_L16 = 41 * MiB;
+constexpr size_t WS_C2 = 42 * MiB;
+constexpr size_t WS_GS2 = 42 * MiB + 512 * 1024;
+constexpr size_t WS_ROWP = 43 * MiB;
 constexpr size_t WS_HN = 48 * MiB;
 constexpr size_t WS_U = 176 * MiB;
 constexpr size_t WS_CB = 240 * MiB;
@@ -50,6 +79,7 @@
 constexpr int CW_TMO = 0, CW_BAR = 4096;
 
 constexpr int RING_BYTES = 131072;
+constexpr int ROWSQ_OFF = 131072;
 constexpr int MISC_OFF = 143360;
 constexpr int LDS_BYTES = 147456;
 constexpr int SSM_SOFF = 65536;
@@ -84,12 +114,13 @@
 __device__ __forceinline__ void gemm_phase(LAS unsigned char* lds, const int K, const Sched& S, const Epi& E) {
     int tid_ = threadIdx.x; asm volatile("" : "+v"(tid_));
     const int tid = tid_, wid = __builtin_amdgcn_readfirstlane(tid >> 6), lane = tid & 63, wr = wid >> 2, wc = wid & 3, fr = lane & 15, fq = lane >> 4;
-    const int nt = K / BK;
+    const int nt = K / BK, krot = S.krot;
     unsigned voffA[2], voffB[2];
 #pragma unroll
     for (int i = 0; i < 2; ++i) { int R, C; stage_rc(tid * 16 + i * 8192, R, C); const int Rb = Epi::PERM ? ((R & ~31) + perm32(R & 31)) : R;
         voffA[i] = (unsigned)(R * K + C) * 2u; voffB[i] = (unsigned)(Rb * K + C) * 2u; }
     const size_t kstep = (size_t)(BK * 2);
+#define PG8_KOFF(t) ((size_t)(((t) + krot) & (nt - 1)) * kstep)
     const size_t hstep = (size_t)HALF * K * 2;
     const unsigned ldsw = (unsigned)wid * 1024u;
     const int aoff = lds_byte(wr * 64 + fr, fq * 8), boff = lds_byte(wc * 32 + fr, fq * 8);
@@ -118,17 +149,18 @@
                 for (int n = 0; n < 2; ++n) acc[a][b][m][n] = (f32x4){0.f, 0.f, 0.f, 0.f};
     bf16x8 At[4][2], B0[2][2], B1[2][2];
     const char* cA = cur.A; const char* cB = cur.B;
+    const size_t k0o = PG8_KOFF(0);
     if constexpr (SP2) {
-        PG8_STAGE(PG8_SB(0, 0), cB, voffB); PG8_STAGE(PG8_SB(0, 1), cB + hstep, voffB); PG8_STAGE(PG8_SA(0, 0), cA, voffA); PG8_STAGE(PG8_SA(0, 1), cA + hstep, voffA);
+        PG8_STAGE(PG8_SB(0, 0), cB + k0o, voffB); PG8_STAGE(PG8_SB(0, 1), cB + k0o + hstep, voffB); PG8_STAGE(PG8_SA(0, 0), cA + k0o, voffA); PG8_STAGE(PG8_SA(0, 1), cA + k0o + hstep, voffA);
         if (wr == 1) PG8_BAR;
         PG8_WAIT_V(2); PG8_BAR;
-        PG8_STAGE(PG8_SB(1, 0), cB + kstep, voffB); PG8_STAGE(PG8_SA(1, 0), cA + kstep, voffA); PG8_STAGE(PG8_SB(1, 1), cB + hstep + kstep, voffB);
+        PG8_STAGE(PG8_SB(1, 0), cB + k0o + kstep, voffB); PG8_STAGE(PG8_SA(1, 0), cA + k0o + kstep, voffA); PG8_STAGE(PG8_SB(1, 1), cB + k0o + hstep + kstep, voffB);
         PG8_WAIT_V(6); PG8_BAR;
     } else {
-        PG8_STAGE(PG8_SB(0, 0), cB, voffB); PG8_STAGE(PG8_SA(0, 0), cA, voffA); PG8_STAGE(PG8_SB(0, 1), cB + hstep, voffB); PG8_STAGE(PG8_SA(0, 1), cA + hstep, voffA);
+        PG8_STAGE(PG8_SB(0, 0), cB + k0o, voffB); PG8_STAGE(PG8_SA(0, 0), cA + k0o, voffA); PG8_STAGE(PG8_SB(0, 1), cB + k0o + hstep, voffB); PG8_STAGE(PG8_SA(0, 1), cA + k0o + hstep, voffA);
         if (wr == 1) PG8_BAR;
         PG8_WAIT_V(4); PG8_BAR;
-        PG8_STAGE(PG8_SB(1, 0), cB + kstep, voffB); PG8_STAGE(PG8_SA(1, 0), cA + kstep, voffA); PG8_STAGE(PG8_SB(1, 1), cB + hstep + kstep, voffB);
+        PG8_STAGE(PG8_SB(1, 0), cB + k0o + kstep, voffB); PG8_STAGE(PG8_SA(1, 0), cA + k0o + kstep, voffA); PG8_STAGE(PG8_SB(1, 1), cB + k0o + hstep + kstep, voffB);
         PG8_WAIT_V(6); PG8_BAR;
     }
     for (;;) {
@@ -136,8 +168,9 @@
         const char* nA = has_next ? nxt.A : cA; const char* nB = has_next ? nxt.B : cB;
         for (int t = 0; t < nt; t += 2) {
             const bool last = (t == nt - 2);
-            const char* a1 = cA + (size_t)(t + 1) * kstep;
-            const char* a2 = last ? nA : cA + (size_t)(t + 2) * kstep; const char* b2 = last ? nB : cB + (size_t)(t + 2) * kstep;
+            const char* a1 = cA + PG8_KOFF(t) + kstep;
+            const size_t k2o = PG8_KOFF(t + 2);
+            const char* a2 = (last ? nA : cA) + k2o; const char* b2 = (last ? nB : cB) + k2o;
             const char* a3 = a2 + kstep; const char* b3 = b2 + kstep;
             if constexpr (SP2) {
             PG8_LDB(B0, 0, 0); PG8_LDB(B1, 0, 1); PG8_SCHED; PG8_LDA(At, 0, 0); PG8_STAGE(PG8_SA(1, 1), a1 + hstep, voffA);
@@ -169,6 +202,7 @@
         }
         if constexpr (ALIGN_EPI) { if (wr == 0) PG8_BAR; }
         const bool zero = E(acc, cur, wr, wc, fr, fq);
+        if constexpr (Epi::EPI_TWICE) { (void)E(acc, cur, wr, wc, fr, fq); }
         if (!has_next) break;
         if (zero) {
 #pragma unroll
@@ -186,6 +220,7 @@
     PG8_WAIT_V(0);
     if constexpr (!ALIGN_EPI) { if (wr == 0) PG8_BAR; }
     PG8_BAR;
+#undef PG8_KOFF
 #undef PG8_SA
 #undef PG8_SB
 #undef PG8_STAGE
@@ -201,22 +236,28 @@
 using pg8::UnitD;
 
 struct SchedGrp {
-    const char* A0; const char* A1; const char* B0; const char* B1; size_t astep, bstep; int NT, nparts, vcu, G;
+    const char* A0; const char* A1; const char* B0; const char* B1; size_t astep, bstep; int NT, nparts, vcu, G, gp, krot, xpa;
     __device__ __forceinline__ bool next(int i, UnitD& u) const {
         const int part = nparts == 2 ? (i & 1) : 0, j = nparts == 2 ? (i >> 1) : i;
         int pm, pn;
         if (G == 256) {
             const int x32 = vcu & ~31, l = vcu & 31;
             if (NT == 2) { if (j >= 2) return false; pm = x32 + 16 * j + (l >> 1); pn = l & 1; }
-            else { const int ntg = NT >> 2; if (j >= NT) return false; pm = x32 + 8 * (j / ntg) + (l >> 2); pn = 4 * (j % ntg) + (l & 3); }
+            else { const int tp = 32 / gp, ntg = NT / tp; if (j >= NT) return false; pm = x32 + gp * (j / ntg) + (l / tp); pn = tp * (j % ntg) + (l % tp); if (xpa == 1) pm = x32 + (l / tp); if (xpa == 2) pm = x32 + gp * ((j / ntg) & 1) + (l / tp); }
         } else { const long id = (long)j * G + vcu; if (id >= (long)NPANEL * NT) return false; pm = (int)(id / NT); pn = (int)(id % NT); }
         u.A = (part ? A1 : A0) + (size_t)pm * astep; u.B = (part ? B1 : B0) + (size_t)pn * bstep; u.pm = pm; u.pn = pn; u.part = part; u.pad = 0; return true;
     }
 };
 
+#define EPI_SCHED __builtin_amdgcn_sched_barrier(0)
+#define EPI_PIPE8(LD, PR, B0, B1) do { LD(0, B0); LD(1, B1); EPI_SCHED; PR(0, B0); EPI_SCHED; LD(2, B0); EPI_SCHED; PR(1, B1); EPI_SCHED; LD(3, B1); EPI_SCHED; PR(2, B0); EPI_SCHED; LD(4, B0); EPI_SCHED; \
+    PR(3, B1); EPI_SCHED; LD(5, B1); EPI_SCHED; PR(4, B0); EPI_SCHED; LD(6, B0); EPI_SCHED; PR(5, B1); EPI_SCHED; LD(7, B1); EPI_SCHED; PR(6, B0); EPI_SCHED; PR(7, B1); EPI_SCHED; } while (0)
+#define EPI_Q_AI(q) ((q) >> 2)
+#define EPI_Q_BJ(q) (((q) >> 1) & 1)
+#define EPI_Q_M(q, i) (2 * ((q) & 1) + (i))
 #define EPI_ROWS for (int ai = 0; ai < 2; ++ai) _Pragma("unroll") for (int m = 0; m < 4; ++m)
 #define PANEL_PTR(pm, off) ((bf16_t*)(panels + (size_t)(pm) * PANEL_BYTES + (off)))
-struct EpiIn { static constexpr bool PERM = true;
+struct EpiIn { static constexpr bool EPI_TWICE = (EPI_REP == 1); static constexpr bool PERM = true;
     bf16_t* U; bf16_t* CB; bf16_t* V; unsigned char* panels;
     __device__ __forceinline__ bool operator()(f32x4 (&acc)[2][2][4][2], const UnitD& u, int wr, int wc, int fr, int fq) const {
         asm volatile("" : "+v"(fr), "+v"(fq));
@@ -242,93 +283,150 @@
                 u32x4 w; w.x = cvt_pk_bf16(v0[0], v0[1]); w.y = cvt_pk_bf16(v0[2], v0[3]); w.z = cvt_pk_bf16(v1[0], v1[1]); w.w = cvt_pk_bf16(v1[2], v1[3]);
                 *(u32x4*)(V + (size_t)(row0 + rowl) * DC + c) = w; }
         } else {
-            bf16_t* dst = PANEL_PTR(u.pm, pn < 12 ? PL_GS : PL_GC); const float lo = pn < 12 ? 0.f : 1e-9f;
-#pragma unroll
-            EPI_ROWS { const int rowl = ai * 128 + wr * 64 + m * 16 + fr;
-#pragma unroll
-                for (int bj = 0; bj < 2; ++bj) { const int c = ((pn - 8) & 3) * 256 + bj * 128 + cb8; f32x4 v0 = acc[ai][bj][m][0], v1 = acc[ai][bj][m][1];
-#pragma unroll
-                    for (int j = 0; j < 4; ++j) { v0[j] = fmaxf(fsigmoid(v0[j]), lo); v1[j] = fmaxf(fsigmoid(v1[j]), lo); }
-                    u32x4 w; w.x = cvt_pk_bf16(v0[0], v0[1]); w.y = cvt_pk_bf16(v0[2], v0[3]); w.z = cvt_pk_bf16(v1[0], v1[1]); w.w = cvt_pk_bf16(v1[2], v1[3]);
-                    *(u32x4*)(dst + (size_t)rowl * D + c) = w; } }
+            bf16_t* dR = PANEL_PTR(u.pm, PL_GS); bf16_t* dC = PANEL_PTR(u.pm, PL_GC);
+#pragma unroll
+            EPI_ROWS { const int rowl = ai * 128 + wr * 64 + m * 16 + fr; const int c = (pn - 8) * 128 + cb8;
+                f32x4 r0, r1, g0, g1;
+#pragma unroll
+                for (int j = 0; j < 4; ++j) { const float es0 = __expf(-acc[ai][0][m][0][j]), ec0 = fminf(__expf(-acc[ai][1][m][0][j]), 1e9f), es1 = __expf(-acc[ai][0][m][1][j]), ec1 = fminf(__expf(-acc[ai][1][m][1][j]), 1e9f);
+                    g0[j] = __builtin_amdgcn_rcpf(1.0f + ec0); g1[j] = __builtin_amdgcn_rcpf(1.0f + ec1);
+                    r0[j] = (1.0f + ec0) * __builtin_amdgcn_rcpf(1.0f + es0); r1[j] = (1.0f + ec1) * __builtin_amdgcn_rcpf(1.0f + es1); }
+                u32x4 w; w.x = cvt_pk_bf16(r0[0], r0[1]); w.y = cvt_pk_bf16(r0[2], r0[3]); w.z = cvt_pk_bf16(r1[0], r1[1]); w.w = cvt_pk_bf16(r1[2], r1[3]);
+                *(u32x4*)(dR + (size_t)rowl * D + c) = w;
+                u32x4 v; v.x = cvt_pk_bf16(g0[0], g0[1]); v.y = cvt_pk_bf16(g0[2], g0[3]); v.z = cvt_pk_bf16(g1[0], g1[1]); v.w = cvt_pk_bf16(g1[2], g1[3]);
+                *(u32x4*)(dC + (size_t)rowl * D + c) = v; }
         }
         return true;
     }
 };
-struct EpiGlu { static constexpr bool PERM = true;
+struct EpiGlu { static constexpr bool EPI_TWICE = false; static constexpr bool PERM = true;
     const bf16_t* YG; const float* bglu; unsigned char* panels;
     __device__ __forceinline__ bool operator()(f32x4 (&acc)[2][2][4][2], const UnitD& u, int wr, int wc, int fr, int fq) const {
         asm volatile("" : "+v"(fr), "+v"(fq));
-        const int cb8 = wc * 32 + 8 * fq, row0 = u.pm * 256; bf16_t* YS = PANEL_PTR(u.pm, PL_YS);
-#pragma unroll
-        for (int bj = 0; bj < 2; ++bj) { const int c = u.pn * 256 + bj * 128 + cb8; const f32x4 b0 = *(const f32x4*)(bglu + c), b1 = *(const f32x4*)(bglu + c + 4);
-#pragma unroll
-            EPI_ROWS { const int rowl = ai * 128 + wr * 64 + m * 16 + fr;
-                const u32x4 y = *(const u32x4*)(YG + (size_t)(row0 + rowl) * DS + c); const f32x4 z0 = acc[ai][bj][m][0] + b0, z1 = acc[ai][bj][m][1] + b1;
-                u32x4 w; w.x = cvt_pk_bf16(bf_lo(y.x) * fsigmoid(z0[0]), bf_hi(y.x) * fsigmoid(z0[1])); w.y = cvt_pk_bf16(bf_lo(y.y) * fsigmoid(z0[2]), bf_hi(y.y) * fsigmoid(z0[3]));
-                w.z = cvt_pk_bf16(bf_lo(y.z) * fsigmoid(z1[0]), bf_hi(y.z) * fsigmoid(z1[1])); w.w = cvt_pk_bf16(bf_lo(y.w) * fsigmoid(z1[2]), bf_hi(y.w) * fsigmoid(z1[3]));
-                *(u32x4*)(YS + (size_t)rowl * DS + c) = w; } }
+        const int cb8 = wc * 32 + 8 * fq; bf16_t* YS = PANEL_PTR(u.pm, PL_YS); const bf16_t* yg = YG + (size_t)u.pm * 256 * DS;
+        const unsigned rbase = (unsigned)(wr * 64 + fr) * DS + u.pn * 256 + cb8;
+        f32x4 ba[2], bb[2];
+#pragma unroll
+        for (int bj = 0; bj < 2; ++bj) { const int c = u.pn * 256 + bj * 128 + cb8; ba[bj] = *(const f32x4*)(bglu + c); bb[bj] = *(const f32x4*)(bglu + c + 4); }
+        u32x4 B0[2], B1[2];
+#define EG_LD(q, B) do { _Pragma("unroll") for (int i = 0; i < 2; ++i) { const unsigned off = rbase + (unsigned)(EPI_Q_AI(q) * 128 + EPI_Q_M(q, i) * 16) * DS + EPI_Q_BJ(q) * 128; B[i] = *(const u32x4*)(yg + off); } } while (0)
+#define EG_PR(q, B) do { constexpr int ai = EPI_Q_AI(q), bj = EPI_Q_BJ(q); _Pragma("unroll") for (int i = 0; i < 2; ++i) { constexpr int m0 = 2 * ((q) & 1); const int m = m0 + i; const unsigned off = rbase + (unsigned)(ai * 128 + m * 16) * DS + bj * 128; \
+            const u32x4 y = B[i]; const f32x4 z0 = acc[ai][bj][m0 + i][0] + ba[bj], z1 = acc[ai][bj][m0 + i][1] + bb[bj]; \
+            u32x4 w; w.x = cvt_pk_bf16(bf_lo(y.x) * fsigmoid(z0[0]), bf_hi(y.x) * fsigmoid(z0[1])); w.y = cvt_pk_bf16(bf_lo(y.y) * fsigmoid(z0[2]), bf_hi(y.y) * fsigmoid(z0[3])); \
+            w.z = cvt_pk_bf16(bf_lo(y.z) * fsigmoid(z1[0]), bf_hi(y.z) * fsigmoid(z1[1])); w.w = cvt_pk_bf16(bf_lo(y.w) * fsigmoid(z1[2]), bf_hi(y.w) * fsigmoid(z1[3])); \
+            *(u32x4*)(YS + off) = w; } } while (0)
+        EPI_PIPE8(EG_LD, EG_PR, B0, B1);
+#undef EG_LD
+#undef EG_PR
         return true;
     }
 };
-struct EpiMerge { static constexpr bool PERM = true;
+struct EpiMerge { static constexpr bool EPI_TWICE = false; static constexpr bool PERM = true;
     unsigned char* panels;
     __device__ __forceinline__ bool operator()(f32x4 (&acc)[2][2][4][2], const UnitD& u, int wr, int wc, int fr, int fq) const {
         asm volatile("" : "+v"(fr), "+v"(fq));
-        const int cb8 = wc * 32 + 8 * fq; const bf16_t* GS = PANEL_PTR(u.pm, PL_GS); const bf16_t* GC = PANEL_PTR(u.pm, PL_GC); bf16_t* MG = PANEL_PTR(u.pm, PL_MG);
-        if (u.part == 0) {
-#pragma unroll
-            EPI_ROWS { const int rowl = ai * 128 + wr * 64 + m * 16 + fr;
-#pragma unroll
-                for (int bj = 0; bj < 2; ++bj) { const int c = u.pn * 256 + bj * 128 + cb8;
-                    const u32x4 a = *(const u32x4*)(GS + (size_t)rowl * D + c), b = *(const u32x4*)(GC + (size_t)rowl * D + c);
-                    f32x4 r0, r1;
-                    r0[0] = bf_lo(a.x) * __builtin_amdgcn_rcpf(bf_lo(b.x)); r0[1] = bf_hi(a.x) * __builtin_amdgcn_rcpf(bf_hi(b.x)); r0[2] = bf_lo(a.y) * __builtin_amdgcn_rcpf(bf_lo(b.y)); r0[3] = bf_hi(a.y) * __builtin_amdgcn_rcpf(bf_hi(b.y));
-                    r1[0] = bf_lo(a.z) * __builtin_amdgcn_rcpf(bf_lo(b.z)); r1[1] = bf_hi(a.z) * __builtin_amdgcn_rcpf(bf_hi(b.z)); r1[2] = bf_lo(a.w) * __builtin_amdgcn_rcpf(bf_lo(b.w)); r1[3] = bf_hi(a.w) * __builtin_amdgcn_rcpf(bf_hi(b.w));
-                    acc[ai][bj][m][0] *= r0; acc[ai][bj][m][1] *= r1; } }
-            return false;
-        }
-#pragma unroll
-        EPI_ROWS { const int rowl = ai * 128 + wr * 64 + m * 16 + fr;
-#pragma unroll
-            for (int bj = 0; bj < 2; ++bj) { const int c = u.pn * 256 + bj * 128 + cb8; const u32x4 b = *(const u32x4*)(GC + (size_t)rowl * D + c);
-                const f32x4 v0 = acc[ai][bj][m][0], v1 = acc[ai][bj][m][1];
-                u32x4 w; w.x = cvt_pk_bf16(v0[0] * bf_lo(b.x), v0[1] * bf_hi(b.x)); w.y = cvt_pk_bf16(v0[2] * bf_lo(b.y), v0[3] * bf_hi(b.y));
-                w.z = cvt_pk_bf16(v1[0] * bf_lo(b.z), v1[1] * bf_hi(b.z)); w.w = cvt_pk_bf16(v1[2] * bf_lo(b.w), v1[3] * bf_hi(b.w));
-                *(u32x4*)(MG + (size_t)rowl * D + c) = w; } }
+        const int cb8 = wc * 32 + 8 * fq; const bf16_t* GT = PANEL_PTR(u.pm, u.part == 0 ? PL_GS : PL_GC); bf16_t* MG = PANEL_PTR(u.pm, PL_MG);
+        const unsigned rbase = (unsigned)(wr * 64 + fr) * D + u.pn * 256 + cb8;
+        u32x4 B0[2], B1[2];
+#define EM_LD(q, B) do { _Pragma("unroll") for (int i = 0; i < 2; ++i) B[i] = *(const u32x4*)(GT + rbase + (unsigned)(EPI_Q_AI(q) * 128 + EPI_Q_M(q, i) * 16) * D + EPI_Q_BJ(q) * 128); } while (0)
+#define EM_PR0(q, B) do { constexpr int ai = EPI_Q_AI(q), bj = EPI_Q_BJ(q), m0 = 2 * ((q) & 1); _Pragma("unroll") for (int i = 0; i < 2; ++i) { const u32x4 a = B[i]; \
+            f32x4 r0, r1; r0[0] = bf_lo(a.x); r0[1] = bf_hi(a.x); r0[2] = bf_lo(a.y); r0[3] = bf_hi(a.y); r1[0] = bf_lo(a.z); r1[1] = bf_hi(a.z); r1[2] = bf_lo(a.w); r1[3] = bf_hi(a.w); \
+            acc[ai][bj][m0 + i][0] *= r0; acc[ai][bj][m0 + i][1] *= r1; } } while (0)
+#define EM_PR1(q, B) do { constexpr int ai = EPI_Q_AI(q), bj = EPI_Q_BJ(q), m0 = 2 * ((q) & 1); _Pragma("unroll") for (int i = 0; i < 2; ++i) { const u32x4 b = B[i]; const f32x4 v0 = acc[ai][bj][m0 + i][0], v1 = acc[ai][bj][m0 + i][1]; \
+            u32x4 w; w.x = cvt_pk_bf16(v0[0] * bf_lo(b.x), v0[1] * bf_hi(b.x)); w.y = cvt_pk_bf16(v0[2] * bf_lo(b.y), v0[3] * bf_hi(b.y)); \
+            w.z = cvt_pk_bf16(v1[0] * bf_lo(b.z), v1[1] * bf_hi(b.z)); w.w = cvt_pk_bf16(v1[2] * bf_lo(b.w), v1[3] * bf_hi(b.w)); \
+            *(u32x4*)(MG + rbase + (unsigned)(ai * 128 + (m0 + i) * 16) * D + bj * 128) = w; } } while (0)
+        if (u.part == 0) { EPI_PIPE8(EM_LD, EM_PR0, B0, B1); return false; }
+        EPI_PIPE8(EM_LD, EM_PR1, B0, B1);
+#undef EM_LD
+#undef EM_PR0
+#undef EM_PR1
         return true;
     }
 };
-struct EpiRes { static constexpr bool PERM = false;
+struct EpiOut { static constexpr bool EPI_TWICE = false; static constexpr bool PERM = true;
+    const float* x; const float* mod; const float* GS2; float* out; bf16_t* HN; float* ROWP; LAS float* rowsq;
+    __device__ __forceinline__ bool operator()(f32x4 (&acc)[2][2][4][2], const UnitD& u, int wr, int wc, int fr, int fq) const {
+        asm volatile("" : "+v"(fr), "+v"(fq));
+        const int cb8 = wc * 32 + 8 * fq; const float* modb = mod + (size_t)(u.pm >> 3) * (NMOD * D); const float* gsb = GS2 + (size_t)(u.pm >> 3) * D;
+        const float* xp = x + (size_t)u.pm * 256 * D; float* op = out + (size_t)u.pm * 256 * D; bf16_t* hp = HN + (size_t)u.pm * 256 * D;
+        const unsigned rbase = (unsigned)(wr * 64 + fr) * D + u.pn * 256 + cb8;
+        f32x4 ga[2], gb[2], na[2], nb[2];
+#pragma unroll
+        for (int bj = 0; bj < 2; ++bj) { const int c = u.pn * 256 + bj * 128 + cb8; ga[bj] = *(const f32x4*)(modb + 2 * D + c); gb[bj] = *(const f32x4*)(modb + 2 * D + c + 4); na[bj] = *(const f32x4*)(gsb + c); nb[bj] = *(const f32x4*)(gsb + c + 4); }
+        float rs[2][4];
+#pragma unroll
+        for (int ai = 0; ai < 2; ++ai)
+#pragma unroll
+            for (int m = 0; m < 4; ++m) rs[ai][m] = 0.f;
+        f32x4 B0[2][2], B1[2][2];
+#define EO_LD(q, B) do { _Pragma("unroll") for (int i = 0; i < 2; ++i) { const unsigned off = rbase + (unsigned)(EPI_Q_AI(q) * 128 + EPI_Q_M(q, i) * 16) * D + EPI_Q_BJ(q) * 128; B[i][0] = *(const f32x4*)(xp + off); B[i][1] = *(const f32x4*)(xp + off + 4); } } while (0)
+#define EO_PR(q, B) do { constexpr int ai = EPI_Q_AI(q), bj = EPI_Q_BJ(q), m0 = 2 * ((q) & 1); _Pragma("unroll") for (int i = 0; i < 2; ++i) { const unsigned off = rbase + (unsigned)(ai * 128 + (m0 + i) * 16) * D + bj * 128; \
+            const f32x4 y0 = B[i][0] + ga[bj] * acc[ai][bj][m0 + i][0], y1 = B[i][1] + gb[bj] * acc[ai][bj][m0 + i][1]; \
+            *(f32x4*)(op + off) = y0; *(f32x4*)(op + off + 4) = y1; \
+            rs[ai][m0 + i] += (y0[0] * y0[0] + y0[1] * y0[1]) + (y0[2] * y0[2] + y0[3] * y0[3]) + (y1[0] * y1[0] + y1[1] * y1[1]) + (y1[2] * y1[2] + y1[3] * y1[3]); \
+            const f32x4 h0 = y0 * na[bj], h1 = y1 * nb[bj]; \
+            u32x4 w; w.x = cvt_pk_bf16(h0[0], h0[1]); w.y = cvt_pk_bf16(h0[2], h0[3]); w.z = cvt_pk_bf16(h1[0], h1[1]); w.w = cvt_pk_bf16(h1[2], h1[3]); \
+            *(u32x4*)(hp + off) = w; } } while (0)
+        EPI_PIPE8(EO_LD, EO_PR, B0, B1);
+#undef EO_LD
+#undef EO_PR
+#pragma unroll
+        for (int ai = 0; ai < 2; ++ai)
+#pragma unroll
+            for (int m = 0; m < 4; ++m) { float v = rs[ai][m]; v += __shfl_xor(v, 16); v += __shfl_xor(v, 32); if (fq == 0) rowsq[wc * 256 + ai * 128 + wr * 64 + m * 16 + fr] = v; }
+        asm volatile("s_waitcnt lgkmcnt(0)" ::: "memory"); __builtin_amdgcn_s_barrier(); asm volatile("" ::: "memory");
+        { const int t = threadIdx.x; if (t < 256) ROWP[((size_t)u.pm * 256 + t) * 4 + u.pn] = (rowsq[t] + rowsq[256 + t]) + (rowsq[512 + t] + rowsq[768 + t]); }
+        asm volatile("s_waitcnt lgkmcnt(0)" ::: "memory"); __builtin_amdgcn_s_barrier(); asm volatile("" ::: "memory");
+        return true;
+    }
+};
+struct EpiRes { static constexpr bool EPI_TWICE = false; static constexpr bool PERM = true;
     const float* base; const float* mod; float* out; int goff; int zero_gate;
     __device__ __forceinline__ bool operator()(f32x4 (&acc)[2][2][4][2], const UnitD& u, int wr, int wc, int fr, int fq) const {
         asm volatile("" : "+v"(fr), "+v"(fq));
-        const int col0 = u.pn * 256 + wc * 32 + 4 * fq; const float* gate = mod + (size_t)(u.pm >> 3) * (NMOD * D) + goff;
+        const int cb8 = wc * 32 + 8 * fq; const float* gate = mod + (size_t)(u.pm >> 3) * (NMOD * D) + goff;
         const float* bp = base + (size_t)u.pm * 256 * D; float* op = out + (size_t)u.pm * 256 * D;
-        f32x4 gv[2][2];
-#pragma unroll
-        for (int bj = 0; bj < 2; ++bj)
-#pragma unroll
-            for (int n = 0; n < 2; ++n) { gv[bj][n] = *(const f32x4*)(gate + col0 + bj * 128 + n * 16); if (zero_gate) gv[bj][n] = (f32x4){0.f, 0.f, 0.f, 0.f}; }
-#pragma unroll
-        EPI_ROWS { const size_t off = (size_t)(ai * 128 + wr * 64 + m * 16 + fr) * D + col0;
-#pragma unroll
-            for (int bj = 0; bj < 2; ++bj)
-#pragma unroll
-                for (int n = 0; n < 2; ++n) { const f32x4 bs = *(const f32x4*)(bp + off + bj * 128 + n * 16); *(f32x4*)(op + off + bj * 128 + n * 16) = bs + gv[bj][n] * acc[ai][bj][m][n]; }
-            asm volatile("" ::: "memory"); }
+        const unsigned rbase = (unsigned)(wr * 64 + fr) * D + u.pn * 256 + cb8;
+        f32x4 ga[2], gb[2];
+#pragma unroll
+        for (int bj = 0; bj < 2; ++bj) { const int c = u.pn * 256 + bj * 128 + cb8; ga[bj] = *(const f32x4*)(gate + c); gb[bj] = *(const f32x4*)(gate + c + 4); if (zero_gate) { ga[bj] = (f32x4){0.f, 0.f, 0.f, 0.f}; gb[bj] = ga[bj]; } }
+        f32x4 B0[2][2], B1[2][2];
+#define ER_LD(q, B) do { _Pragma("unroll") for (int i = 0; i < 2; ++i) { const unsigned off = rbase + (unsigned)(EPI_Q_AI(q) * 128 + EPI_Q_M(q, i) * 16) * D + EPI_Q_BJ(q) * 128; B[i][0] = *(const f32x4*)(bp + off); B[i][1] = *(const f32x4*)(bp + off + 4); } } while (0)
+#define ER_PR(q, B) do { constexpr int ai = EPI_Q_AI(q), bj = EPI_Q_BJ(q), m0 = 2 * ((q) & 1); _Pragma("unroll") for (int i = 0; i < 2; ++i) { const unsigned off = rbase + (unsigned)(ai * 128 + (m0 + i) * 16) * D + bj * 128; \
+            *(f32x4*)(op + off) = B[i][0] + ga[bj] * acc[ai][bj][m0 + i][0]; *(f32x4*)(op + off + 4) = B[i][1] + gb[bj] * acc[ai][bj][m0 + i][1]; } } while (0)
+        EPI_PIPE8(ER_LD, ER_PR, B0, B1);
+#undef ER_LD
+#undef ER_PR
         return true;
     }
 };
-struct EpiRelu2 { static constexpr bool PERM = true;
-    unsigned char* panels;
+struct EpiRelu2 { static constexpr bool EPI_TWICE = (EPI_REP == 2 || EPI_REP == 3); static constexpr bool PERM = true;
+    unsigned char* panels; unsigned char* dummy; const float* C2; const float* ROWP; mutable int pass;
     __device__ __forceinline__ bool operator()(f32x4 (&acc)[2][2][4][2], const UnitD& u, int wr, int wc, int fr, int fq) const {
         asm volatile("" : "+v"(fr), "+v"(fq));
         const int cb8 = wc * 32 + 8 * fq; bf16_t* HID = PANEL_PTR(u.pm, 0);
+        const float* c2b = C2 + (size_t)(u.pm >> 3) * DFF; const float* rp = ROWP + (size_t)u.pm * 256 * 4;
+        if (EPI_REP == 3 && ((pass++) & 1)) {
+            unsigned char* dp = dummy + (size_t)(blockIdx.x * 8 + wr * 4 + wc) * 16384 + (fq * 16 + fr) * 16;
+#pragma unroll
+            EPI_ROWS {
+#pragma unroll
+                for (int bj = 0; bj < 2; ++bj) { f32x4 v0 = acc[ai][bj][m][0], v1 = acc[ai][bj][m][1];
+#pragma unroll
+                    for (int j = 0; j < 4; ++j) { const float a = fmaxf(v0[j], 0.f), b = fmaxf(v1[j], 0.f); v0[j] = a * a; v1[j] = b * b; }
+                    u32x4 w; w.x = cvt_pk_bf16(v0[0], v0[1]); w.y = cvt_pk_bf16(v0[2], v0[3]); w.z = cvt_pk_bf16(v1[0], v1[1]); w.w = cvt_pk_bf16(v1[2], v1[3]);
+                    *(u32x4*)(dp + ((ai * 4 + m) * 2 + bj) * 1024) = w; } }
+            return true;
+        }
+        f32x4 ca[2], cb[2];
+#pragma unroll
+        for (int bj = 0; bj < 2; ++bj) { const int c = u.pn * 256 + bj * 128 + cb8; ca[bj] = *(const f32x4*)(c2b + c); cb[bj] = *(const f32x4*)(c2b + c + 4); }
 #pragma unroll
         EPI_ROWS { const int rowl = ai * 128 + wr * 64 + m * 16 + fr;
-#pragma unroll
-            for (int bj = 0; bj < 2; ++bj) { const int c = u.pn * 256 + bj * 128 + cb8; f32x4 v0 = acc[ai][bj][m][0], v1 = acc[ai][bj][m][1];
+            const f32x4 p = *(const f32x4*)(rp + (size_t)rowl * 4); const float rstd = rsqrtf(((p[0] + p[1]) + (p[2] + p[3])) * (1.f / D) + RMS_EPS);
+#pragma unroll
+            for (int bj = 0; bj < 2; ++bj) { const int c = u.pn * 256 + bj * 128 + cb8; f32x4 v0 = acc[ai][bj][m][0] * rstd + ca[bj], v1 = acc[ai][bj][m][1] * rstd + cb[bj];
 #pragma unroll
                 for (int j = 0; j < 4; ++j) { const float a = fmaxf(v0[j], 0.f), b = fmaxf(v1[j], 0.f); v0[j] = a * a; v1[j] = b * b; }
                 u32x4 w; w.x = cvt_pk_bf16(v0[0], v0[1]); w.y = cvt_pk_bf16(v0[2], v0[3]); w.z = cvt_pk_bf16(v1[0], v1[1]); w.w = cvt_pk_bf16(v1[2], v1[3]);
@@ -410,34 +508,51 @@
     LDS_WAIT(); asm volatile("" ::: "memory");
 }
 __device__ __forceinline__ int map_in(int nd) {
-    if (nd < 1024 || nd >= 2048) return nd;
-    const int t = (nd - 1024) >> 8, i = (nd - 1024) & 255;
-    return i < 128 ? 1024 + 128 * t + i : 1536 + 128 * t + (i - 128);
-}
-
-__device__ __forceinline__ void mod_item(LAS unsigned char* lds, int cg, const float* c, const float* w_ada, const float* b_ada, float* mod, int tid, int wave, int lane) {
+    if (nd < 1024) return nd;
+    if (nd < 2048) { const int t = (nd - 1024) >> 8, i = (nd - 1024) & 255; return i < 128 ? 1024 + 128 * t + i : 1536 + 128 * t + (i - 128); }
+    const int t = (nd - 2048) >> 8, i = (nd - 2048) & 255;
+    return i < 128 ? 2048 + 128 * t + i : 3072 + 128 * t + (i - 128);
+}
+
+template <int MODE>
+__device__ __forceinline__ void mod_item(LAS unsigned char* lds, int cg, const float* c, const float* w_ada, const float* b_ada, float* mod, int ldw, int ldo, int tid, int wave, int lane) {
+    asm volatile("" : "+v"(tid), "+v"(lane));
     LAS float* cact = (LAS float*)lds;
-    for (int i = tid; i < BATCH * D; i += 512) { const float v = c[i]; cact[i] = v * __builtin_amdgcn_rcpf(1.0f + __expf(-v)); }
-    __syncthreads();
-    float acc[32];
-#pragma unroll
-    for (int b = 0; b < 32; ++b) acc[b] = 0.f;
-    const float* wp = w_ada + (size_t)(wave * 128) * (NMOD * D) + cg * 64 + lane;
-    for (int k4 = 0; k4 < 32; ++k4) {
-        const float w0 = wp[(size_t)(4 * k4 + 0) * (NMOD * D)], w1 = wp[(size_t)(4 * k4 + 1) * (NMOD * D)], w2 = wp[(size_t)(4 * k4 + 2) * (NMOD * D)], w3 = wp[(size_t)(4 * k4 + 3) * (NMOD * D)];
-#pragma unroll
-        for (int b = 0; b < 32; ++b) { const f32x4 cv = *(const LAS f32x4*)(cact + b * D + wave * 128 + 4 * k4); acc[b] += cv[0] * w0 + cv[1] * w1 + cv[2] * w2 + cv[3] * w3; }
+    for (int i = tid; i < BATCH * D; i += 512) { float v; if (MODE == 0) { const float t = c[i]; v = t * __builtin_amdgcn_rcpf(1.0f + __expf(-t)); } else v = c[(size_t)(i >> 10) * (NMOD * D) + (i & 1023)];
+        cact[(i >> 10) * 1025 + (i & 1023)] = v; }
+    __syncthreads();
+    const int ct = wave & 1, ks = wave >> 1;
+    const float* wp = w_ada + (size_t)(ks * 256 + (lane >> 5)) * ldw + cg * 64 + ct * 32 + (lane & 31);
+    const LAS float* ap = cact + (lane & 31) * 1025 + ks * 256 + (lane >> 5);
+    f32x16 acc;
+#pragma unroll
+    for (int i = 0; i < 16; ++i) acc[i] = 0.f;
+    float wn[32];
+#pragma unroll
+    for (int i = 0; i < 32; ++i) wn[i] = wp[(size_t)(2 * i) * ldw];
+#pragma unroll 1
+    for (int g = 0; g < 4; ++g) {
+        float wc[32];
+#pragma unroll
+        for (int i = 0; i < 32; ++i) wc[i] = wn[i];
+        if (g < 3) {
+#pragma unroll
+            for (int i = 0; i < 32; ++i) wn[i] = wp[(size_t)(64 * (g + 1) + 2 * i) * ldw];
+        }
+#pragma unroll
+        for (int i = 0; i < 32; ++i) acc = __builtin_amdgcn_mfma_f32_32x32x2f32(ap[64 * g + 2 * i], wc[i], acc, 0, 0, 0);
     }
     __syncthreads();
     LAS float* part = (LAS float*)lds;
 #pragma unroll
-    for (int b = 0; b < 32; ++b) part[(wave * 32 + b) * 64 + lane] = acc[b];
-    __syncthreads();
-#pragma unroll
-    for (int i = 0; i < 4; ++i) { const int o = tid + 512 * i, b = o >> 6, col = o & 63; float s = 0.f;
-#pragma unroll
-        for (int w = 0; w < 8; ++w) s += part[(w * 32 + b) * 64 + col];
-        mod[b * (NMOD * D) + cg * 64 + col] = s + b_ada[cg * 64 + col]; }
+    for (int r = 0; r < 16; ++r) part[(wave * 16 + r) * 64 + lane] = acc[r];
+    __syncthreads();
+#pragma unroll
+    for (int i = 0; i < 4; ++i) { const int o = tid + 512 * i, t = o >> 10, r = (o >> 6) & 15, l = o & 63; float s = 0.f;
+#pragma unroll
+        for (int k = 0; k < 4; ++k) s += part[((k * 2 + t) * 16 + r) * 64 + l];
+        const int b = (r & 3) + 8 * (r >> 2) + 4 * (l >> 5), col = cg * 64 + t * 32 + (l & 31);
+        mod[(size_t)b * ldo + col] = s + (MODE == 0 ? b_ada[col] : 0.f); }
     __syncthreads();
 }
 
@@ -616,7 +731,7 @@
     bf16_t* WoutT = (bf16_t*)(ws + WS_WOUT); bf16_t* W1T = (bf16_t*)(ws + WS_W1); bf16_t* W2T = (bf16_t*)(ws + WS_W2);
     bf16_t* Bt1 = (bf16_t*)(ws + WS_BT1); bf16_t* Bt2 = (bf16_t*)(ws + WS_BT2); float* lam16 = (float*)(ws + WS_L16);
     bf16_t* HN = (bf16_t*)(ws + WS_HN); bf16_t* Ub = (bf16_t*)(ws + WS_U); bf16_t* CBb = (bf16_t*)(ws + WS_CB); bf16_t* Vb = (bf16_t*)(ws + WS_V); bf16_t* YGb = (bf16_t*)(ws + WS_YG);
-    unsigned char* panels = ws + WS_PANEL;
+    unsigned char* panels = ws + WS_PANEL; float* C2 = (float*)(ws + WS_C2); float* ROWP = (float*)(ws + WS_ROWP); float* GS2 = (float*)(ws + WS_GS2);
 
     if (tid < 32) MISC[tid] = 0u;
     __syncthreads();
@@ -632,7 +747,7 @@
 #pragma unroll 1
       for (int rep = 0; rep < NREP(0); ++rep) {
         for (int it = vcu; it < 128; it += G) {
-            if (it < 96) mod_item(lds, it, cvec, w_ada, b_ada, mod, tid, wave, lane);
+            if (it < 96) mod_item<0>(lds, it, cvec, w_ada, b_ada, mod, NMOD * D, NMOD * D, tid, wave, lane);
             else ssm_mats_item(lds, it - 96, lam_re, lam_im, log_dt, b_re, b_im, c_re, c_im, d_skip, Bt1, Bt2, lam16, tid);
         }
         {
@@ -657,17 +772,21 @@
     }
     if (IN(1)) {
 #pragma unroll 1
-      for (int rep = 0; rep < NREP(1); ++rep)
+      for (int rep = 0; rep < NREP(1); ++rep) {
         for (int pm = vcu; pm < NPANEL; pm += G) { const float* modb = mod + (size_t)(pm >> 3) * (NMOD * D);
             norm_mod_rows(x + (size_t)pm * 256 * D, norm1_g, modb + 0 * D, modb + 1 * D, HN + (size_t)pm * 256 * D, wave, lane); }
+        __syncthreads();
+        for (int i = vcu * 512 + tid; i < BATCH * D; i += G * 512) GS2[i] = norm2_g[i & (D - 1)] * (1.0f + mod[(size_t)(i >> 10) * (NMOD * D) + 4 * D + (i & (D - 1))]);
+        for (int it = vcu; it < DFF / 64; it += G) mod_item<1>(lds, it, mod + 3 * D, w_ff1, nullptr, C2, DFF, DFF, tid, wave, lane);
+      }
       SEAM(1);
     }
     if (IN(2)) {
 #pragma unroll 1
       for (int rep = 0; rep < NREP(2); ++rep) {
-        SchedGrp S{(const char*)HN, (const char*)HN, (const char*)WinT, (const char*)WinT, (size_t)256 * D * 2, (size_t)256 * D * 2, INC / 256, 1, vcu, G};
+        SchedGrp S{(const char*)HN, (const char*)HN, (const char*)WinT, (const char*)WinT, (size_t)256 * D * 2, (size_t)256 * D * 2, INC / 256, 1, vcu, G, GP16, KROT(vcu), 0};
         EpiIn E{Ub, CBb, Vb, panels};
-        pg8::gemm_phase<EpiIn, SchedGrp, true, true>(lds, D, S, E);
+        pg8::gemm_phase<EpiIn, SchedGrp, PG_ALIGN, PG_SP2>(lds, D, S, E);
       }
       SEAM(2);
     }
@@ -682,52 +801,45 @@
     if (IN(4)) {
 #pragma unroll 1
       for (int rep = 0; rep < NREP(4); ++rep) {
-        SchedGrp S{(const char*)YGb, (const char*)YGb, (const char*)WgluT, (const char*)WgluT, (size_t)256 * DS * 2, (size_t)256 * DS * 2, DS / 256, 1, vcu, G};
+        SchedGrp S{(const char*)YGb, (const char*)YGb, (const char*)WgluT, (const char*)WgluT, (size_t)256 * DS * 2, (size_t)256 * DS * 2, DS / 256, 1, vcu, G, 16, KROT(vcu), 0};
         EpiGlu E{YGb, b_glu, panels};
-        pg8::gemm_phase<EpiGlu, SchedGrp, true, true>(lds, DS, S, E);
+        pg8::gemm_phase<EpiGlu, SchedGrp, PG_ALIGN, PG_SP2>(lds, DS, S, E);
       }
       SEAM(4);
     }
     if (IN(5)) {
 #pragma unroll 1
       for (int rep = 0; rep < NREP(5); ++rep) {
-        SchedGrp S{(const char*)(panels + PL_YS), (const char*)(panels + PL_YC), (const char*)PssmT, (const char*)PconvT, PANEL_BYTES, (size_t)256 * DS * 2, D / 256, 2, vcu, G};
+        SchedGrp S{(const char*)(panels + PL_YS), (const char*)(panels + PL_YC), (const char*)PssmT, (const char*)PconvT, PANEL_BYTES, (size_t)256 * DS * 2, D / 256, 2, vcu, G, 8, KROT(vcu), 0};
         EpiMerge E{panels};
-        pg8::gemm_phase<EpiMerge, SchedGrp, true, true>(lds, DS, S, E);
+        pg8::gemm_phase<EpiMerge, SchedGrp, PG_ALIGN, PG_SP2>(lds, DS, S, E);
       }
       SEAM(5);
     }
     if (IN(6)) {
 #pragma unroll 1
       for (int rep = 0; rep < NREP(6); ++rep) {
-        SchedGrp S{(const char*)(panels + PL_MG), (const char*)(panels + PL_MG), (const char*)WoutT, (const char*)WoutT, PANEL_BYTES, (size_t)256 * D * 2, D / 256, 1, vcu, G};
-        EpiRes E{x, mod, out, 2 * D, 0};
-        pg8::gemm_phase<EpiRes, SchedGrp, true, true>(lds, D, S, E);
+        SchedGrp S{(const char*)(panels + PL_MG), (const char*)(panels + PL_MG), (const char*)WoutT, (const char*)WoutT, PANEL_BYTES, (size_t)256 * D * 2, D / 256, 1, vcu, G, 8, KROT(vcu), 0};
+        EpiOut E{x, mod, GS2, out, HN, ROWP, (LAS float*)(lds + ROWSQ_OFF)};
+        pg8::gemm_phase<EpiOut, SchedGrp, true, PG_SP2>(lds, D, S, E);
       }
       SEAM(6);
     }
-    if (IN(7)) {
-#pragma unroll 1
-      for (int rep = 0; rep < NREP(7); ++rep)
-        for (int pm = vcu; pm < NPANEL; pm += G) { const float* modb = mod + (size_t)(pm >> 3) * (NMOD * D);
-            norm_mod_rows(out + (size_t)pm * 256 * D, norm2_g, modb + 3 * D, modb + 4 * D, HN + (size_t)pm * 256 * D, wave, lane); }
-      SEAM(7);
-    }
     if (IN(8)) {
 #pragma unroll 1
       for (int rep = 0; rep < NREP(8); ++rep) {
-        SchedGrp S{(const char*)HN, (const char*)HN, (const char*)W1T, (const char*)W1T, (size_t)256 * D * 2, (size_t)256 * D * 2, DFF / 256, 1, vcu, G};
-        EpiRelu2 E{panels};
-        pg8::gemm_phase<EpiRelu2, SchedGrp, true, true>(lds, D, S, E);
+        SchedGrp S{(const char*)HN, (const char*)HN, (const char*)W1T, (const char*)W1T, (size_t)256 * D * 2, (size_t)256 * D * 2, DFF / 256, 1, vcu, G, GP16, (NREP(8) == 2 && rep == 0) ? XP_KROT(vcu) : KROT(vcu), (NREP(8) == 2 && rep == 0) ? XP_A : 0};
+        EpiRelu2 E{panels, ws + WS_U, C2, ROWP, 0};
+        pg8::gemm_phase<EpiRelu2, SchedGrp, PG_ALIGN, PG_SP2>(lds, D, S, E);
       }
       SEAM(8);
     }
     if (IN(9)) {
 #pragma unroll 1
       for (int rep = 0; rep < NREP(9); ++rep) {
-        SchedGrp S{(const char*)panels, (const char*)panels, (const char*)W2T, (const char*)W2T, PANEL_BYTES, (size_t)256 * DFF * 2, D / 256, 1, vcu, G};
+        SchedGrp S{(const char*)panels, (const char*)panels, (const char*)W2T, (const char*)W2T, PANEL_BYTES, (size_t)256 * DFF * 2, D / 256, 1, vcu, G, 8, KROT(vcu), 0};
         EpiRes E{out, mod, out, 5 * D, (NREP(9) == 2 && rep == 0) ? 1 : 0};
-        pg8::gemm_phase<EpiRes, SchedGrp, true, true>(lds, DFF, S, E);
+        pg8::gemm_phase<EpiRes, SchedGrp, PG_ALIGN, PG_SP2>(lds, DFF, S, E);
       }
       SEAM(9);
     }
```

New measurement: 2.236 ms. 3.1% less time.
